# Kernel optimization log

Measured on AMD Instinct MI355X. Metric: run time of the kernel, lower is better.

Reference implementation:

```python
"""Two-layer hybrid decoder trunk (interleaved + parallel head groups).

Layer 0 (even): RMSNorm -> one combined input projection partitioned into
  gated linear attention (GLA, chunked) heads and forgetting-attention (FoX) heads
  -> concat -> one output projection -> residual; RMSNorm -> SwiGLU -> residual.
Layer 1 (odd): RMSNorm -> one combined input projection partitioned into
  Griffin RG-LRU channel blocks (short conv + real-gated recurrence, GeLU gate branch)
  and stick-breaking attention heads -> concat -> one output projection -> residual;
  RMSNorm -> SwiGLU -> residual.
Final RMSNorm.
Input x: (BATCH, SEQ, D_MODEL) float32. Output: (BATCH, SEQ, D_MODEL).
No positional encoding anywhere: order enters only through causal decays / recurrence.
"""
import jax, jax.numpy as jnp
from jax import lax
import numpy as np

D_MODEL = 4096
BATCH = 4
SEQ = 2048
DEPTH = 2

MIX_WIDTH = D_MODEL
EPS = 1e-6
Q_BLOCK = 128
GLA_HEADS = 4
GLA_DK = D_MODEL // 16
GLA_DV = D_MODEL // 8
GLA_QK = GLA_HEADS * GLA_DK
GLA_V = GLA_HEADS * GLA_DV
GLA_GATE_RANK = 16
GLA_GATE_TAU = 16.0
GLA_CHUNK = 64
FOX_HEAD_DIM = 128
FOX_W = MIX_WIDTH // 2
FOX_HEADS = FOX_W // FOX_HEAD_DIM
RG_WIDTH = MIX_WIDTH // 2
RG_BLOCK = 256
RG_BLOCKS = RG_WIDTH // RG_BLOCK
RG_CONV = 4
RG_C = 8.0
SB_HEAD_DIM = 128
SB_W = MIX_WIDTH // 2
SB_HEADS = SB_W // SB_HEAD_DIM
D_FF = -(-8 * D_MODEL // (3 * 256)) * 256
N_EVEN = (DEPTH + 1) // 2
N_ODD = DEPTH // 2
AB_SIZES = (GLA_QK, GLA_QK, GLA_V, GLA_V, GLA_GATE_RANK, FOX_W, FOX_W, FOX_W, FOX_HEADS)
CD_SIZES = (RG_WIDTH, RG_WIDTH, SB_W, SB_W, SB_W)
AB_IN = sum(AB_SIZES)
CD_IN = sum(CD_SIZES)
AB_OUT = GLA_V + FOX_W
CD_OUT = RG_WIDTH + SB_W


def rmsnorm(x, g):
    xf = x.astype(jnp.float32)
    y = xf * lax.rsqrt(jnp.mean(xf * xf, axis=-1, keepdims=True) + EPS)
    return (y * g.astype(jnp.float32)).astype(x.dtype)


def split_cols(t, sizes):
    idx = [int(v) for v in np.cumsum(sizes)[:-1]]
    return jnp.split(t, idx, axis=-1)


def gla_chunked(q, k, v, log_a):
    B, S, H, K = q.shape
    V = v.shape[-1]
    n = S // GLA_CHUNK

    def to_chunks(t):
        return t.reshape(B, n, GLA_CHUNK, H, t.shape[-1]).transpose(1, 0, 3, 2, 4).astype(jnp.float32)

    qc, kc, vc, ac = to_chunks(q), to_chunks(k), to_chunks(v), to_chunks(log_a)
    bc = jnp.cumsum(ac, axis=-2)
    causal = jnp.tril(jnp.ones((GLA_CHUNK, GLA_CHUNK), bool))

    def step(state, inp):
        qi, ki, vi, bi = inp
        inter = jnp.einsum('bhtk,bhkv->bhtv', qi * jnp.exp(bi), state)
        diff = bi[:, :, :, None, :] - bi[:, :, None, :, :]
        decay = jnp.exp(jnp.where(causal[:, :, None], diff, -jnp.inf))
        scores = jnp.einsum('bhtk,bhsk,bhtsk->bhts', qi, ki, decay)
        intra = jnp.einsum('bhts,bhsv->bhtv', scores, vi)
        b_last = bi[:, :, -1:, :]
        k_dec = ki * jnp.exp(b_last - bi)
        state = jnp.exp(b_last[:, :, 0, :])[..., None] * state + jnp.einsum('bhsk,bhsv->bhkv', k_dec, vi)
        return state, inter + intra

    state0 = jnp.zeros((B, H, K, V), jnp.float32)
    _, out = lax.scan(step, state0, (qc, kc, vc, bc))
    return out.transpose(1, 0, 3, 2, 4).reshape(B, S, H, V)


def forgetting_attention(q, k, v, log_f):
    B, S, H, Dh = q.shape
    n = S // Q_BLOCK
    c = jnp.cumsum(log_f.astype(jnp.float32), axis=1).transpose(0, 2, 1)
    qb = q.reshape(B, n, Q_BLOCK, H, Dh).transpose(1, 0, 2, 3, 4)
    cb = c.reshape(B, H, n, Q_BLOCK).transpose(2, 0, 1, 3)
    pos_k = jnp.arange(S)
    scale = Dh ** -0.5

    def block(args):
        qi, ci, i = args
        pos_q = i * Q_BLOCK + jnp.arange(Q_BLOCK)
        logits = (jnp.einsum('bqhd,bkhd->bhqk', qi, k).astype(jnp.float32) * scale
                  + ci[:, :, :, None] - c[:, :, None, :])
        logits = jnp.where(pos_k[None, :] <= pos_q[:, None], logits, -jnp.inf)
        p = jax.nn.softmax(logits, axis=-1)
        return jnp.einsum('bhqk,bkhd->bqhd', p.astype(v.dtype), v)

    out = lax.map(block, (qb, cb, jnp.arange(n)))
    return out.transpose(1, 0, 2, 3, 4).reshape(B, S, H, Dh)


def stick_breaking_attention(q, k, v):
    B, S, H, Dh = q.shape
    n = S // Q_BLOCK
    qb = q.reshape(B, n, Q_BLOCK, H, Dh).transpose(1, 0, 2, 3, 4)
    pos_k = jnp.arange(S)
    scale = Dh ** -0.5

    def block(args):
        qi, i = args
        pos_q = i * Q_BLOCK + jnp.arange(Q_BLOCK)
        mask = (pos_k[None, :] < pos_q[:, None])[None, None]
        z = jnp.einsum('bqhd,bkhd->bhqk', qi, k).astype(jnp.float32) * scale
        log_beta = jax.nn.log_sigmoid(z)
        log_1m = jnp.where(mask, jax.nn.log_sigmoid(-z), 0.0)
        suffix = lax.cumsum(log_1m, axis=3, reverse=True) - log_1m
        a = jnp.where(mask, jnp.exp(log_beta + suffix), 0.0)
        return jnp.einsum('bhqk,bkhd->bqhd', a.astype(v.dtype), v)

    out = lax.map(block, (qb, jnp.arange(n)))
    return out.transpose(1, 0, 2, 3, 4).reshape(B, S, H, Dh)


def rg_lru_branch(xb, conv_w, conv_b, w_x, b_x, w_a, b_a, lam):
    B, S, W = xb.shape
    xc = lax.conv_general_dilated(xb, conv_w[:, None, :].astype(xb.dtype), window_strides=(1,),
                                  padding=[(RG_CONV - 1, 0)], dimension_numbers=('NWC', 'WIO', 'NWC'),
                                  feature_group_count=W) + conv_b
    xg = xc.reshape(B, S, RG_BLOCKS, RG_BLOCK)
    gate_x = jax.nn.sigmoid(jnp.einsum('bsgi,gij->bsgj', xg, w_x).reshape(B, S, W) + b_x)
    gate_a = jax.nn.sigmoid(jnp.einsum('bsgi,gij->bsgj', xg, w_a).reshape(B, S, W) + b_a)
    log_a = -RG_C * gate_a.astype(jnp.float32) * jax.nn.softplus(-lam.astype(jnp.float32))
    a = jnp.exp(log_a)
    u = jnp.sqrt(-jnp.expm1(2.0 * log_a)) * (gate_x * xc).astype(jnp.float32)

    def combine(left, right):
        a_l, b_l = left
        a_r, b_r = right
        return a_l * a_r, a_r * b_l + b_r

    _, h = lax.associative_scan(combine, (a, u), axis=1)
    return h.astype(xb.dtype)


def even_mixer(u, w_in, gla_w_gate_up, gla_b_gate, gla_norm, fox_b_f, w_out):
    B, S, _ = u.shape
    proj = u @ w_in
    gq, gk, gv, gg, glr, fq, fk, fv, ff = split_cols(proj, AB_SIZES)
    gq = gq.reshape(B, S, GLA_HEADS, GLA_DK) * (GLA_DK ** -0.5)
    gk = gk.reshape(B, S, GLA_HEADS, GLA_DK)
    gv = gv.reshape(B, S, GLA_HEADS, GLA_DV)
    log_alpha = jax.nn.log_sigmoid((glr @ gla_w_gate_up + gla_b_gate).astype(jnp.float32)) / GLA_GATE_TAU
    log_alpha = log_alpha.reshape(B, S, GLA_HEADS, GLA_DK)
    o_gla = gla_chunked(gq, gk, gv, log_alpha).astype(u.dtype)
    o_gla = rmsnorm(o_gla, gla_norm) * jax.nn.silu(gg.reshape(B, S, GLA_HEADS, GLA_DV))
    o_gla = o_gla.reshape(B, S, GLA_V)
    fq = fq.reshape(B, S, FOX_HEADS, FOX_HEAD_DIM)
    fk = fk.reshape(B, S, FOX_HEADS, FOX_HEAD_DIM)
    fv = fv.reshape(B, S, FOX_HEADS, FOX_HEAD_DIM)
    log_f = jax.nn.log_sigmoid((ff + fox_b_f).astype(jnp.float32))
    o_fox = forgetting_attention(fq, fk, fv, log_f).reshape(B, S, FOX_W)
    return jnp.concatenate([o_gla, o_fox], axis=-1) @ w_out


def odd_mixer(u, w_in, conv_w, conv_b, w_x, b_x, w_a, b_a, lam, w_out):
    B, S, _ = u.shape
    proj = u @ w_in
    ry, rx, sq, sk, sv = split_cols(proj, CD_SIZES)
    o_rg = rg_lru_branch(rx, conv_w, conv_b, w_x, b_x, w_a, b_a, lam) * jax.nn.gelu(ry)
    sq = sq.reshape(B, S, SB_HEADS, SB_HEAD_DIM)
    sk = sk.reshape(B, S, SB_HEADS, SB_HEAD_DIM)
    sv = sv.reshape(B, S, SB_HEADS, SB_HEAD_DIM)
    o_sb = stick_breaking_attention(sq, sk, sv).reshape(B, S, SB_W)
    return jnp.concatenate([o_rg, o_sb], axis=-1) @ w_out


def swiglu(u, w_gate, w_up, w_down):
    return (jax.nn.silu(u @ w_gate) * (u @ w_up)) @ w_down


def setup_inputs(seed: int = 0) -> dict:
    key = jax.random.key(seed)
    ks = jax.random.split(key, 24)
    f32 = jnp.float32

    def nrm(k, shape, fan_in):
        return jax.random.normal(k, shape, f32) * (fan_in ** -0.5)

    def gain(k, shape):
        return 1.0 + 0.02 * jax.random.normal(k, shape, f32)

    def small(k, shape):
        return 0.01 * jax.random.normal(k, shape, f32)

    u = jax.random.uniform(ks[21], (N_ODD, RG_WIDTH), f32, minval=0.9, maxval=0.999)
    p = u ** (1.0 / RG_C)
    rg_lambda = jnp.log(p) - jnp.log1p(-p)
    return {
        'x': jax.random.normal(ks[0], (BATCH, SEQ, D_MODEL), f32),
        'norm_mix': gain(ks[1], (DEPTH, D_MODEL)),
        'norm_ffn': gain(ks[2], (DEPTH, D_MODEL)),
        'ffn_w_gate': nrm(ks[3], (DEPTH, D_MODEL, D_FF), D_MODEL),
        'ffn_w_up': nrm(ks[4], (DEPTH, D_MODEL, D_FF), D_MODEL),
        'ffn_w_down': nrm(ks[5], (DEPTH, D_FF, D_MODEL), D_FF),
        'ab_w_in': nrm(ks[6], (N_EVEN, D_MODEL, AB_IN), D_MODEL),
        'gla_w_gate_up': nrm(ks[7], (N_EVEN, GLA_GATE_RANK, GLA_QK), GLA_GATE_RANK),
        'gla_b_gate': small(ks[8], (N_EVEN, GLA_QK)),
        'gla_norm': gain(ks[9], (N_EVEN, GLA_DV)),
        'fox_b_f': 3.0 + 0.5 * jax.random.normal(ks[10], (N_EVEN, FOX_HEADS), f32),
        'ab_w_out': nrm(ks[11], (N_EVEN, AB_OUT, D_MODEL), AB_OUT),
        'cd_w_in': nrm(ks[12], (N_ODD, D_MODEL, CD_IN), D_MODEL),
        'rg_conv_w': nrm(ks[13], (N_ODD, RG_CONV, RG_WIDTH), RG_CONV),
        'rg_conv_b': small(ks[14], (N_ODD, RG_WIDTH)),
        'rg_w_x': nrm(ks[15], (N_ODD, RG_BLOCKS, RG_BLOCK, RG_BLOCK), RG_BLOCK),
        'rg_b_x': small(ks[16], (N_ODD, RG_WIDTH)),
        'rg_w_a': nrm(ks[17], (N_ODD, RG_BLOCKS, RG_BLOCK, RG_BLOCK), RG_BLOCK),
        'rg_b_a': small(ks[18], (N_ODD, RG_WIDTH)),
        'rg_lambda': rg_lambda,
        'cd_w_out': nrm(ks[19], (N_ODD, CD_OUT, D_MODEL), CD_OUT),
        'final_norm': gain(ks[20], (D_MODEL,)),
    }


def reference(x, norm_mix, norm_ffn, ffn_w_gate, ffn_w_up, ffn_w_down, ab_w_in, gla_w_gate_up,
              gla_b_gate, gla_norm, fox_b_f, ab_w_out, cd_w_in, rg_conv_w, rg_conv_b, rg_w_x,
              rg_b_x, rg_w_a, rg_b_a, rg_lambda, cd_w_out, final_norm):
    h = x
    for layer in range(DEPTH):
        i = layer // 2
        u = rmsnorm(h, norm_mix[layer])
        if layer % 2 == 0:
            h = h + even_mixer(u, ab_w_in[i], gla_w_gate_up[i], gla_b_gate[i], gla_norm[i],
                               fox_b_f[i], ab_w_out[i])
        else:
            h = h + odd_mixer(u, cd_w_in[i], rg_conv_w[i], rg_conv_b[i], rg_w_x[i], rg_b_x[i],
                              rg_w_a[i], rg_b_a[i], rg_lambda[i], cd_w_out[i])
        u = rmsnorm(h, norm_ffn[layer])
        h = h + swiglu(u, ffn_w_gate[layer], ffn_w_up[layer], ffn_w_down[layer])
    return rmsnorm(h, final_norm)
```

## Files before the change

kernel.hip:

```cpp
#include <hip/hip_runtime.h>
#include <cstdio>
#include <cstdint>

#define LAS __attribute__((address_space(3)))
#define GAS __attribute__((address_space(1)))
typedef unsigned short bf16_t;
typedef short bf16x8 __attribute__((ext_vector_type(8)));
typedef short s16x4 __attribute__((ext_vector_type(4)));
typedef float f32x4 __attribute__((ext_vector_type(4)));
typedef float f32x2 __attribute__((ext_vector_type(2)));
typedef float f32x16 __attribute__((ext_vector_type(16)));
typedef unsigned u32x4 __attribute__((ext_vector_type(4)));
typedef unsigned u32x2 __attribute__((ext_vector_type(2)));

constexpr int DM = 4096, NB = 4, SEQ = 2048, MTOK = NB * SEQ;
constexpr int DFF = 11008;
constexpr int AB_MAIN = 12288;
constexpr int AB_IN = 12320, CD_IN = 10240;
constexpr int PJ_GQ = 0, PJ_GK = 1024, PJ_GV = 2048, PJ_GG = 4096, PJ_FQ = 6144, PJ_FK = 8192, PJ_FV = 10240;
constexpr int PJ_RY = 0, PJ_RX = 2048, PJ_SQ = 4096, PJ_SK = 6144, PJ_SV = 8192;
constexpr float EPS = 1e-6f;

__device__ __forceinline__ unsigned cvt_pk_bf16(float lo, float hi) { unsigned r; asm volatile("v_cvt_pk_bf16_f32 %0, %1, %2" : "=v"(r) : "v"(lo), "v"(hi)); return r; }
__device__ __forceinline__ float bf2f(bf16_t v) { return __uint_as_float(((unsigned)v) << 16); }
__device__ __forceinline__ float bflo(unsigned w) { return __uint_as_float(w << 16); }
__device__ __forceinline__ float bfhi(unsigned w) { return __uint_as_float(w & 0xffff0000u); }
__device__ __forceinline__ bf16_t f2bf(float f) { return (bf16_t)(cvt_pk_bf16(f, 0.f) & 0xffffu); }
__device__ __forceinline__ int crow(int r, int hi) { return (r & 3) + 8 * (r >> 2) + 4 * hi; }
__device__ __forceinline__ bf16x8 pack8(float a0, float a1, float a2, float a3, float a4, float a5, float a6, float a7) {
    u32x4 w = {cvt_pk_bf16(a0, a1), cvt_pk_bf16(a2, a3), cvt_pk_bf16(a4, a5), cvt_pk_bf16(a6, a7)}; return __builtin_bit_cast(bf16x8, w); }
__device__ __forceinline__ float wave_sum(float v) {
#pragma unroll
    for (int o = 1; o < 64; o <<= 1) v += __shfl_xor(v, o);
    return v; }
__device__ __forceinline__ float log_sigmoid_acc(float x) { return fminf(x, 0.f) - log1pf(expf(-fabsf(x))); }
#define LDS_WAIT() asm volatile("s_waitcnt lgkmcnt(0)" ::: "memory")
#define VM_WAIT() asm volatile("s_waitcnt vmcnt(0)" ::: "memory")
#define MFMA32(a, b, c) __builtin_amdgcn_mfma_f32_32x32x16_bf16((a), (b), (c), 0, 0, 0)
typedef LAS const char* lds_cptr;
__device__ __forceinline__ s16x4 vtr(lds_cptr p) { return __builtin_bit_cast(s16x4, __builtin_amdgcn_ds_read_tr16_b64_v4i16((LAS s16x4*)p)); }
__device__ __forceinline__ bf16x8 cat4(s16x4 lo, s16x4 hi) { bf16x8 r; r[0] = lo[0]; r[1] = lo[1]; r[2] = lo[2]; r[3] = lo[3]; r[4] = hi[0]; r[5] = hi[1]; r[6] = hi[2]; r[7] = hi[3]; return r; }

namespace pg8 {
#define PG8_LAS __attribute__((address_space(3)))
typedef unsigned short bf16_t;
typedef short bf16x8 __attribute__((ext_vector_type(8)));
typedef float f32x4 __attribute__((ext_vector_type(4)));
typedef unsigned u32x4 __attribute__((ext_vector_type(4)));
constexpr int BM = 256, BK = 64, HALF = 128, HTB = HALF * BK * 2  , STAGE_BYTES = 8 * HTB, NXCD = 8, WGM = 8;

__host__ __device__ __forceinline__ int lds_byte(int r, int c) { const int st = (r >> 4) * 2 + (c >> 5), rr = r & 15, cc = c & 31, ob = rr * 64 + cc * 2; return st * 1024 + (ob ^ (((ob >> 9) & 1) << 5)); }
__host__ __device__ __forceinline__ void stage_rc(int b, int& R, int& C) { const int st = b / 1024, sb = b % 1024, swz = sb ^ (((sb >> 9) & 1) << 5); R = (st >> 1) * 16 + swz / 64; C = (st & 1) * 32 + (swz % 64) / 2; }
__host__ __device__ __forceinline__ int perm32(int rho) { const int n = rho >> 4, i = rho & 15; return 8 * (i >> 2) + 4 * n + (i & 3); }

struct Unit { int pm, pn; };
struct Gemm { const bf16_t* A; const bf16_t* Bt; int M, N, K; };

struct StaticOrder {
    int nM, nN, nwg, G, c;
    __host__ __device__ void init(int M, int N, int G_, int c_) { nM = M / BM; nN = N / BM; nwg = nM * nN; G = G_; c = c_; }
    __host__ __device__ bool next(int i, Unit& u) const {
        const long L = (long)i * G + c; if (L >= nwg) return false;
        int wgid = (int)L; { const int q = nwg / NXCD, r = nwg % NXCD, xcd = wgid % NXCD, off = wgid / NXCD; wgid = (xcd < r ? xcd * (q + 1) : r * (q + 1) + (xcd - r) * q) + off; }
        const int nig = WGM * nN, gid = wgid / nig, fm = gid * WGM, gsz = (nM - fm) < WGM ? (nM - fm) : WGM;
        u.pm = fm + ((wgid % nig) % gsz); u.pn = (wgid % nig) / gsz; return true;
    }
    __device__ __forceinline__ void a_ready(const Unit&) const {}
    __device__ __forceinline__ void done(const Unit&) const {}
};
__device__ __forceinline__ unsigned cvt_pk_bf16(float lo, float hi) { unsigned r; asm volatile("v_cvt_pk_bf16_f32 %0, %1, %2" : "=v"(r) : "v"(lo), "v"(hi)); return r; }
constexpr float RMS_EPS = 1e-6f, RMS_INV_D = 1.0f / 4096.0f, SSQ_FIX = 16777216.0f, SSQ_UNFIX = 1.0f / 16777216.0f;
typedef unsigned long long ssq_t;
__device__ __forceinline__ float ssq_rstd(const ssq_t* ssq, int row) { return __builtin_amdgcn_rsqf((float)ssq[row] * (SSQ_UNFIX * RMS_INV_D) + RMS_EPS); }

template <bool SCALE> struct EpiBf16 {
    static constexpr bool PERM = true, AFTER_DRAIN = false;
    bf16_t* O; int ldc; const ssq_t* ssq;
    __device__ __forceinline__ void operator()(const f32x4 (&acc)[2][2][4][2], const Unit& u, int wr, int wc, int fr, int fq) const {
        const int row0 = u.pm * BM + wr * 64 + fr, col0 = u.pn * BM + wc * 32 + 8 * fq;
#pragma unroll
        for (int ai = 0; ai < 2; ++ai)
#pragma unroll
            for (int m = 0; m < 4; ++m) { const int row = row0 + ai * HALF + m * 16; bf16_t* rowp = O + (size_t)row * ldc + col0;
                float rs = 1.0f; if (SCALE) rs = ssq_rstd(ssq, row);
#pragma unroll
                for (int bj = 0; bj < 2; ++bj) { const f32x4 v0 = acc[ai][bj][m][0] * rs, v1 = acc[ai][bj][m][1] * rs;
                    u32x4 w; w.x = cvt_pk_bf16(v0[0], v0[1]); w.y = cvt_pk_bf16(v0[2], v0[3]); w.z = cvt_pk_bf16(v1[0], v1[1]); w.w = cvt_pk_bf16(v1[2], v1[3]);
                    *(u32x4*)(rowp + bj * HALF) = w; } }
    }
};
template <bool BASE_F32> struct EpiRes {
    static constexpr bool PERM = true, AFTER_DRAIN = false;
    const void* base; bf16_t* out; int ldc; ssq_t* ssq;
    __device__ __forceinline__ void operator()(const f32x4 (&acc)[2][2][4][2], const Unit& u, int wr, int wc, int fr, int fq) const {
        const int row0 = u.pm * BM + wr * 64 + fr, col0 = u.pn * BM + wc * 32 + 8 * fq;
#pragma unroll
        for (int ai = 0; ai < 2; ++ai)
#pragma unroll
            for (int m = 0; m < 4; ++m) { const int row = row0 + ai * HALF + m * 16; const size_t off = (size_t)row * ldc + col0; float q = 0.f;
#pragma unroll
                for (int bj = 0; bj < 2; ++bj) { f32x4 v0 = acc[ai][bj][m][0], v1 = acc[ai][bj][m][1];
                    if (BASE_F32) { const float* bp = (const float*)base + off + bj * HALF; v0 += *(const f32x4*)bp; v1 += *(const f32x4*)(bp + 4); }
                    else { const u32x4 r = *(const u32x4*)((const bf16_t*)base + off + bj * HALF);
                        v0 += (f32x4){__uint_as_float(r.x << 16), __uint_as_float(r.x & 0xffff0000u), __uint_as_float(r.y << 16), __uint_as_float(r.y & 0xffff0000u)};
                        v1 += (f32x4){__uint_as_float(r.z << 16), __uint_as_float(r.z & 0xffff0000u), __uint_as_float(r.w << 16), __uint_as_float(r.w & 0xffff0000u)}; }
                    q += ((v0[0] * v0[0] + v0[1] * v0[1]) + (v0[2] * v0[2] + v0[3] * v0[3])) + ((v1[0] * v1[0] + v1[1] * v1[1]) + (v1[2] * v1[2] + v1[3] * v1[3]));
                    u32x4 w; w.x = cvt_pk_bf16(v0[0], v0[1]); w.y = cvt_pk_bf16(v0[2], v0[3]); w.z = cvt_pk_bf16(v1[0], v1[1]); w.w = cvt_pk_bf16(v1[2], v1[3]);
                    *(u32x4*)(out + off + bj * HALF) = w; }
                q += __shfl_xor(q, 16); q += __shfl_xor(q, 32);
                if (fq == 0) atomicAdd(ssq + row, (ssq_t)(q * SSQ_FIX + 0.5f));
                asm volatile("" ::: "memory"); }
    }
};
struct EpiSwiGLU {
    static constexpr bool PERM = true, AFTER_DRAIN = false;
    bf16_t* O; int ldc; const ssq_t* ssq;
    __device__ __forceinline__ void operator()(const f32x4 (&acc)[2][2][4][2], const Unit& u, int wr, int wc, int fr, int fq) const {
        const int row0 = u.pm * BM + wr * 64 + fr, col0 = u.pn * HALF + wc * 32 + 8 * fq;
#pragma unroll
        for (int ai = 0; ai < 2; ++ai)
#pragma unroll
            for (int m = 0; m < 4; ++m) { const int row = row0 + ai * HALF + m * 16; bf16_t* rowp = O + (size_t)row * ldc + col0; float a[8];
                const float rs = ssq_rstd(ssq, row);
#pragma unroll
                for (int n = 0; n < 2; ++n)
#pragma unroll
                    for (int i = 0; i < 4; ++i) { const float g = acc[ai][0][m][n][i] * rs, up = acc[ai][1][m][n][i] * rs; a[4 * n + i] = g * up * __builtin_amdgcn_rcpf(1.0f + __expf(-g)); }
                u32x4 w; w.x = cvt_pk_bf16(a[0], a[1]); w.y = cvt_pk_bf16(a[2], a[3]); w.z = cvt_pk_bf16(a[4], a[5]); w.w = cvt_pk_bf16(a[6], a[7]);
                *(u32x4*)rowp = w; }
    }
};

template <class Epi, class Sched, bool ALIGN_EPI = false, bool SP2 = false>
__device__ __forceinline__ void gemm_phase(PG8_LAS unsigned char* lds, const Gemm g, const Sched& S, const Epi& E) {
    const int tid = threadIdx.x, wid = __builtin_amdgcn_readfirstlane(tid >> 6), lane = tid & 63, wr = wid >> 2, wc = wid & 3, fr = lane & 15, fq = lane >> 4;
    const int K = g.K, nt = K / BK;
    unsigned voffA[2], voffB[2];
#pragma unroll
    for (int i = 0; i < 2; ++i) { int R, C; stage_rc(tid * 16 + i * 8192, R, C); const int Rb = Epi::PERM ? ((R & ~31) + perm32(R & 31)) : R;
        voffA[i] = (unsigned)(R * K + C) * 2u; voffB[i] = (unsigned)(Rb * K + C) * 2u; }
    const size_t kstep = (size_t)(BK * 2);
    const size_t hstep = (size_t)HALF * K * 2;
    const size_t tstep = 2 * hstep;
    const unsigned ldsw = (unsigned)wid * 1024u;
    const int aoff = lds_byte(wr * 64 + fr, fq * 8), boff = lds_byte(wc * 32 + fr, fq * 8);
#define PG8_SA(b, h) (((b) * 2 + (h)) * HTB)
#define PG8_SB(b, h) ((4 + (b) * 2 + (h)) * HTB)
#define PG8_STAGE(bufoff, gbase, voff) do { _Pragma("unroll") for (int _i = 0; _i < 2; ++_i) \
        __builtin_amdgcn_global_load_lds((const unsigned*)((const char*)(gbase) + (voff)[_i]), (PG8_LAS unsigned*)(lds + (bufoff) + ldsw + _i * 8192), 16, 0, 0); } while (0)
#define PG8_LDA(dst, b, h) do { _Pragma("unroll") for (int m = 0; m < 4; ++m) _Pragma("unroll") for (int k = 0; k < 2; ++k) dst[m][k] = *(const PG8_LAS bf16x8*)(lds + PG8_SA(b, h) + aoff + m * 2048 + k * 1024); } while (0)
#define PG8_LDB(dst, b, h) do { _Pragma("unroll") for (int n = 0; n < 2; ++n) _Pragma("unroll") for (int k = 0; k < 2; ++k) dst[n][k] = *(const PG8_LAS bf16x8*)(lds + PG8_SB(b, h) + boff + n * 2048 + k * 1024); } while (0)
#define PG8_MMA(ai, bj, At, Bt) do { __builtin_amdgcn_s_setprio(1); _Pragma("unroll") for (int m = 0; m < 4; ++m) _Pragma("unroll") for (int n = 0; n < 2; ++n) _Pragma("unroll") for (int k = 0; k < 2; ++k) \
        acc[ai][bj][m][n] = __builtin_amdgcn_mfma_f32_16x16x32_bf16(Bt[n][k], At[m][k], acc[ai][bj][m][n], 0, 0, 0); __builtin_amdgcn_s_setprio(0); } while (0)
#define PG8_WAIT_V(n) asm volatile("s_waitcnt vmcnt(" #n ")" ::: "memory")
#define PG8_WAIT_L(n) asm volatile("s_waitcnt lgkmcnt(" #n ")" ::: "memory")
#define PG8_BAR __builtin_amdgcn_s_barrier()
#define PG8_SCHED __builtin_amdgcn_sched_barrier(0)
    Unit cur, nxt; int ui = 0;
    if (!S.next(0, cur)) return;
    f32x4 acc[2][2][4][2];
#pragma unroll
    for (int a = 0; a < 2; ++a)
#pragma unroll
        for (int b = 0; b < 2; ++b)
#pragma unroll
            for (int m = 0; m < 4; ++m)
#pragma unroll
                for (int n = 0; n < 2; ++n) acc[a][b][m][n] = (f32x4){0.f, 0.f, 0.f, 0.f};
    bf16x8 At[4][2], B0[2][2], B1[2][2];
    const char* cA = (const char*)g.A + (size_t)cur.pm * tstep; const char* cB = (const char*)g.Bt + (size_t)cur.pn * tstep;
    S.a_ready(cur);
    if constexpr (SP2) {
        PG8_STAGE(PG8_SB(0, 0), cB, voffB); PG8_STAGE(PG8_SB(0, 1), cB + hstep, voffB); PG8_STAGE(PG8_SA(0, 0), cA, voffA); PG8_STAGE(PG8_SA(0, 1), cA + hstep, voffA);
        if (wr == 1) PG8_BAR;
        PG8_WAIT_V(2); PG8_BAR;
        PG8_STAGE(PG8_SB(1, 0), cB + kstep, voffB); PG8_STAGE(PG8_SA(1, 0), cA + kstep, voffA); PG8_STAGE(PG8_SB(1, 1), cB + hstep + kstep, voffB);
        PG8_WAIT_V(6); PG8_BAR;
    } else {
        PG8_STAGE(PG8_SB(0, 0), cB, voffB); PG8_STAGE(PG8_SA(0, 0), cA, voffA); PG8_STAGE(PG8_SB(0, 1), cB + hstep, voffB); PG8_STAGE(PG8_SA(0, 1), cA + hstep, voffA);
        if (wr == 1) PG8_BAR;
        PG8_WAIT_V(4); PG8_BAR;
        PG8_STAGE(PG8_SB(1, 0), cB + kstep, voffB); PG8_STAGE(PG8_SA(1, 0), cA + kstep, voffA); PG8_STAGE(PG8_SB(1, 1), cB + hstep + kstep, voffB);
        PG8_WAIT_V(6); PG8_BAR;
    }
    for (;;) {
        const bool has_next = S.next(ui + 1, nxt);
        const char* nA = has_next ? (const char*)g.A + (size_t)nxt.pm * tstep : cA; const char* nB = has_next ? (const char*)g.Bt + (size_t)nxt.pn * tstep : cB;
        for (int t = 0; t < nt; t += 2) {
            const bool last = (t == nt - 2);
            const char* a1 = cA + (size_t)(t + 1) * kstep;
            const char* a2 = last ? nA : cA + (size_t)(t + 2) * kstep; const char* b2 = last ? nB : cB + (size_t)(t + 2) * kstep;
            const char* a3 = a2 + kstep; const char* b3 = b2 + kstep;
            if (last && has_next) S.a_ready(nxt);
            if constexpr (SP2) {
            PG8_LDB(B0, 0, 0); PG8_LDB(B1, 0, 1); PG8_SCHED; PG8_LDA(At, 0, 0); PG8_STAGE(PG8_SA(1, 1), a1 + hstep, voffA);
            PG8_WAIT_V(8); PG8_WAIT_L(0); PG8_BAR; PG8_MMA(0, 0, At, B0); PG8_MMA(0, 1, At, B1); PG8_BAR; PG8_SCHED;
            PG8_LDA(At, 0, 1); PG8_STAGE(PG8_SB(0, 0), b2, voffB); PG8_STAGE(PG8_SB(0, 1), b2 + hstep, voffB); PG8_STAGE(PG8_SA(0, 0), a2, voffA);
            PG8_WAIT_V(8); PG8_WAIT_L(0); PG8_BAR; PG8_MMA(1, 0, At, B0); PG8_MMA(1, 1, At, B1); PG8_BAR; PG8_SCHED;
            PG8_LDB(B0, 1, 0); PG8_LDB(B1, 1, 1); PG8_SCHED; PG8_LDA(At, 1, 0); PG8_STAGE(PG8_SA(0, 1), a2 + hstep, voffA);
            PG8_WAIT_V(8); PG8_WAIT_L(0); PG8_BAR; PG8_MMA(0, 0, At, B0); PG8_MMA(0, 1, At, B1); PG8_BAR; PG8_SCHED;
            PG8_LDA(At, 1, 1); PG8_STAGE(PG8_SB(1, 0), b3, voffB); PG8_STAGE(PG8_SB(1, 1), b3 + hstep, voffB); PG8_STAGE(PG8_SA(1, 0), a3, voffA);
            PG8_WAIT_V(8); PG8_WAIT_L(0); PG8_BAR; PG8_MMA(1, 0, At, B0); PG8_MMA(1, 1, At, B1); PG8_BAR; PG8_SCHED;
            } else {
            PG8_LDB(B0, 0, 0); PG8_SCHED; PG8_LDA(At, 0, 0); PG8_STAGE(PG8_SA(1, 1), a1 + hstep, voffA);
            PG8_WAIT_L(8); PG8_BAR; PG8_WAIT_L(0); PG8_MMA(0, 0, At, B0); PG8_BAR; PG8_SCHED;
            PG8_LDB(B1, 0, 1); PG8_STAGE(PG8_SB(0, 0), b2, voffB);
            PG8_BAR; PG8_WAIT_L(0); PG8_MMA(0, 1, At, B1); PG8_BAR;
            PG8_LDA(At, 0, 1); PG8_STAGE(PG8_SA(0, 0), a2, voffA);
            PG8_BAR; PG8_WAIT_L(0); PG8_MMA(1, 0, At, B0); PG8_BAR; PG8_SCHED;
            PG8_STAGE(PG8_SB(0, 1), b2 + hstep, voffB);
            PG8_WAIT_V(6); PG8_BAR; PG8_MMA(1, 1, At, B1); PG8_BAR;
            PG8_LDB(B0, 1, 0); PG8_SCHED; PG8_LDA(At, 1, 0); PG8_STAGE(PG8_SA(0, 1), a2 + hstep, voffA);
            PG8_WAIT_L(8); PG8_BAR; PG8_WAIT_L(0); PG8_MMA(0, 0, At, B0); PG8_BAR; PG8_SCHED;
            PG8_LDB(B1, 1, 1); PG8_STAGE(PG8_SB(1, 0), b3, voffB);
            PG8_BAR; PG8_WAIT_L(0); PG8_MMA(0, 1, At, B1); PG8_BAR;
            PG8_LDA(At, 1, 1); PG8_STAGE(PG8_SA(1, 0), a3, voffA);
            PG8_BAR; PG8_WAIT_L(0); PG8_MMA(1, 0, At, B0); PG8_BAR; PG8_SCHED;
            PG8_STAGE(PG8_SB(1, 1), b3 + hstep, voffB);
            PG8_WAIT_V(6); PG8_BAR; PG8_MMA(1, 1, At, B1); PG8_BAR;
            }
        }
        if constexpr (ALIGN_EPI) { if (wr == 0) PG8_BAR; }
        if constexpr (!Epi::AFTER_DRAIN) { E(acc, cur, wr, wc, fr, fq); S.done(cur); }
        if (!has_next) break;
#pragma unroll
        for (int a = 0; a < 2; ++a)
#pragma unroll
            for (int b = 0; b < 2; ++b)
#pragma unroll
                for (int m = 0; m < 4; ++m)
#pragma unroll
                    for (int n = 0; n < 2; ++n) acc[a][b][m][n] = (f32x4){0.f, 0.f, 0.f, 0.f};
        cur = nxt; cA = nA; cB = nB; ++ui;
        if constexpr (ALIGN_EPI) { if (wr == 1) PG8_BAR; }
    }
    PG8_WAIT_V(0);
    if constexpr (!ALIGN_EPI) { if (wr == 0) PG8_BAR; }
    PG8_BAR;
    if constexpr (Epi::AFTER_DRAIN) { E.fused(acc, cur, wr, wc, fr, fq, lds, wid, lane); S.done(cur); }
#undef PG8_SA
#undef PG8_SB
#undef PG8_STAGE
#undef PG8_LDA
#undef PG8_LDB
#undef PG8_MMA
#undef PG8_WAIT_V
#undef PG8_WAIT_L
#undef PG8_BAR
#undef PG8_SCHED
}
}
#define XB_TMO      128
#define XB_XCNT(j)  (256  + 64 * (j))
#define XB_XSUB(j)  (1280 + 64 * (j))
#define XB_XGEN(j)  (2304 + 64 * (j))
#define XB_TOP      3328
#define XB_TOPGEN   3392
#define XCD_BAR_WORDS 3456
#define XB_SPIN_CAP (1u << 18)

__device__ __forceinline__ unsigned xb_ld(unsigned* p)              { return __hip_atomic_load(p, __ATOMIC_RELAXED, __HIP_MEMORY_SCOPE_AGENT); }
__device__ __forceinline__ unsigned xb_add(unsigned* p, unsigned v) { return __hip_atomic_fetch_add(p, v, __ATOMIC_RELAXED, __HIP_MEMORY_SCOPE_AGENT); }
__device__ __forceinline__ unsigned xb_xcc_id() { return (unsigned)__builtin_amdgcn_s_getreg((3 << 11) | 20) & 0xFu; }
#define XB_SPIN(cond, bar) do { unsigned _sp = 0; while (cond) { __builtin_amdgcn_s_sleep(1); \
    if ((++_sp & 255u) == 0u) { if (xb_ld(&(bar)[XB_TMO])) break; if (_sp > XB_SPIN_CAP) { atomicAdd(&(bar)[XB_TMO], 1u); break; } } } } while (0)

struct XcdBarrier {
    unsigned* bar; unsigned x;
    volatile LAS unsigned* st;
};

__device__ __forceinline__ XcdBarrier xcd_barrier_post(unsigned* bar, volatile LAS unsigned* st) {
    XcdBarrier b; b.bar = bar; b.x = xb_xcc_id(); b.st = st;
    if (threadIdx.x == 0) (void)xb_add(&bar[XB_XCNT(b.x)], 1u);
    return b;
}
__device__ __forceinline__ void xcd_barrier_complete(unsigned* bar, unsigned x, unsigned& nloc, unsigned& nx) {
    const unsigned G = gridDim.x * gridDim.y * gridDim.z;
    unsigned sum, cnt, mine, sp = 0u;
    for (;;) {
        sum = 0u; cnt = 0u; mine = 0u;
#pragma unroll
        for (unsigned j = 0; j < 16; ++j) { const unsigned c = xb_ld(&bar[XB_XCNT(j)]); sum += c; cnt += (c > 0u) ? 1u : 0u; mine = (j == x) ? c : mine; }
        if (sum == G) break;
        __builtin_amdgcn_s_sleep(1);
        if ((++sp & 255u) == 0u) { if (xb_ld(&bar[XB_TMO])) break; if (sp > XB_SPIN_CAP) { atomicAdd(&bar[XB_TMO], 1u); break; } }
    }
    nloc = mine > 0u ? mine : 1u; nx = cnt > 0u ? cnt : 1u;
}

__device__ __forceinline__ void xcd_barrier(const XcdBarrier& b) {
    asm volatile("s_waitcnt vmcnt(0)" ::: "memory");
    __syncthreads();
    if (threadIdx.x == 0) {
        unsigned* bar = b.bar;
        __builtin_amdgcn_s_waitcnt(0);
        unsigned nloc = b.st[0], nx = b.st[1];
        if (nloc == 0u) { xcd_barrier_complete(bar, b.x, nloc, nx); b.st[0] = nloc; b.st[1] = nx; }
        const unsigned old = xb_add(&bar[XB_XSUB(b.x)], 1u);
        const unsigned gen = old / nloc;
        if (old + 1u == (gen + 1u) * nloc) {
            __builtin_amdgcn_fence(__ATOMIC_RELEASE, "agent");
            asm volatile("s_waitcnt vmcnt(0)" ::: "memory");
            const unsigned og = xb_add(&bar[XB_TOP], 1u);
            const unsigned tg = og / nx;
            if (og + 1u == (tg + 1u) * nx) xb_add(&bar[XB_TOPGEN], 1u);
            else XB_SPIN(xb_ld(&bar[XB_TOPGEN]) == tg, bar);
            __builtin_amdgcn_fence(__ATOMIC_ACQUIRE, "agent");
            xb_add(&bar[XB_XGEN(b.x)], 1u);
            asm volatile("s_waitcnt vmcnt(0)" ::: "memory");
        } else {
            XB_SPIN(xb_ld(&bar[XB_XGEN(b.x)]) == gen, bar);
            __builtin_amdgcn_fence(__ATOMIC_ACQUIRE, "agent");
            asm volatile("s_waitcnt vmcnt(0)" ::: "memory");
        }
    }
    __syncthreads();
}
constexpr size_t MiB = 1u << 20;
constexpr size_t WS_CTL = 0, CTL_ZERO_BYTES = 1 * MiB;
constexpr size_t WS_WAB_IN = 1 * MiB, WS_WAB_OUT = 97 * MiB, WS_WGU0 = 129 * MiB, WS_WDN0 = 301 * MiB, WS_WCD_IN = 387 * MiB, WS_WCD_OUT = 467 * MiB, WS_WGU1 = 499 * MiB, WS_WDN1 = 671 * MiB;
constexpr size_t WS_WSMALL = 757 * MiB, WS_WRG = 758 * MiB;
constexpr size_t WS_U = 760 * MiB, WS_PROJ = 824 * MiB, WS_O = 1016 * MiB, WS_H = 1080 * MiB;
constexpr size_t WS_ACT = WS_PROJ;
constexpr size_t WS_SMALL32 = 1208 * MiB, WS_CF = 1209 * MiB, WS_QT = 1210 * MiB, WS_KDT = 1226 * MiB, WS_PM = 1242 * MiB, WS_GDEC = 1246 * MiB, WS_ORAW = 1247 * MiB, WS_SSQ = 1311 * MiB;
constexpr size_t WS_END = 1313 * MiB;
constexpr int CW_BAR = 4096, CW_SSQ = 131072;

constexpr int RING_BYTES = 131072;
constexpr int LDSCTL_OFF = RING_BYTES, MISC_OFF = LDSCTL_OFF + 320;
constexpr int LDS_BYTES = 147456;
constexpr int NWAVES = 8, NTHR = 512;

struct Params {
    const float *x, *norm_mix, *norm_ffn, *ffn_w_gate, *ffn_w_up, *ffn_w_down, *ab_w_in, *gla_w_gate_up, *gla_b_gate, *gla_norm, *fox_b_f, *ab_w_out,
                *cd_w_in, *rg_conv_w, *rg_conv_b, *rg_w_x, *rg_b_x, *rg_w_a, *rg_b_a, *rg_lambda, *cd_w_out, *final_norm;
    float* out; unsigned char* ws; int ph_lo, ph_hi;
};

__device__ __forceinline__ void tr_item(const float* W, int ldn, int K, int n_src0, bf16_t* WT, int row_dst0, LAS float* scr, int kb, int lane, const float* gain = nullptr) {
    const int k0 = 64 * kb, c = lane & 7;
    f32x4 g0 = {1.f, 1.f, 1.f, 1.f}, g1 = {1.f, 1.f, 1.f, 1.f};
    if (gain) { g0 = *(const f32x4*)(gain + k0 + 8 * c); g1 = *(const f32x4*)(gain + k0 + 8 * c + 4); }
#pragma unroll 8
    for (int i = 0; i < 32; ++i) { const int kk = 2 * i + (lane >> 5); scr[kk * 33 + (lane & 31)] = W[(size_t)(k0 + kk) * ldn + n_src0 + (lane & 31)]; }
    LDS_WAIT(); asm volatile("" ::: "memory");
#pragma unroll
    for (int j = 0; j < 4; ++j) { const int n = (lane >> 3) + 8 * j; const LAS float* s = scr + (8 * c) * 33 + n;
        u32x4 o; o.x = cvt_pk_bf16(s[0 * 33] * g0.x, s[1 * 33] * g0.y); o.y = cvt_pk_bf16(s[2 * 33] * g0.z, s[3 * 33] * g0.w); o.z = cvt_pk_bf16(s[4 * 33] * g1.x, s[5 * 33] * g1.y); o.w = cvt_pk_bf16(s[6 * 33] * g1.z, s[7 * 33] * g1.w);
        *(u32x4*)(WT + (size_t)(row_dst0 + n) * K + k0 + 8 * c) = o; }
    LDS_WAIT(); asm volatile("" ::: "memory");
}
#define TR_JOB(W_, ldn_, K_, nsrc0_, ncols_, WT_, rdst0_, gain_) { constexpr int nnb_ = (ncols_) / 32, nit_ = ((K_) / 64) * nnb_; \
    if (r < nit_) { const int kb_ = r / nnb_, nb_ = r % nnb_; tr_item((W_), (ldn_), (K_), (nsrc0_) + 32 * nb_, (WT_), (rdst0_) + 32 * nb_, scr, kb_, lane, (gain_)); continue; } r -= nit_; }
#define TR_JOB_GU(W_, WT_, off_, gain_) { constexpr int nnb_ = DFF / 32, nit_ = (DM / 64) * nnb_; \
    if (r < nit_) { const int kb_ = r / nnb_, nb_ = r % nnb_, c0_ = 32 * nb_; tr_item((W_), DFF, DM, c0_, (WT_), 256 * (c0_ / 128) + (c0_ % 128) + (off_), scr, kb_, lane, (gain_)); continue; } r -= nit_; }

__device__ __forceinline__ void rms_row_bf16(const float* xrow, const float* g, bf16_t* orow, int lane) {
    const f32x4* xr = (const f32x4*)xrow + lane; const f32x4* gr = (const f32x4*)g + lane;
    f32x4 v[16]; float s = 0.f;
#pragma unroll
    for (int j = 0; j < 16; ++j) { v[j] = xr[64 * j]; s += (v[j].x * v[j].x + v[j].y * v[j].y) + (v[j].z * v[j].z + v[j].w * v[j].w); }
    const float rstd = 1.0f / sqrtf(wave_sum(s) * (1.0f / DM) + EPS);
    u32x2* o8 = (u32x2*)orow + lane;
#pragma unroll
    for (int j = 0; j < 16; ++j) { const f32x4 gg = gr[64 * j]; u32x2 w; w.x = cvt_pk_bf16(v[j].x * rstd * gg.x, v[j].y * rstd * gg.y); w.y = cvt_pk_bf16(v[j].z * rstd * gg.z, v[j].w * rstd * gg.w); o8[64 * j] = w; }
}
__device__ __forceinline__ void rms_row_f32(const float* xrow, const float* g, float* orow, int lane) {
    const f32x4* xr = (const f32x4*)xrow + lane; const f32x4* gr = (const f32x4*)g + lane;
    f32x4 v[16]; float s = 0.f;
#pragma unroll
    for (int j = 0; j < 16; ++j) { v[j] = xr[64 * j]; s += (v[j].x * v[j].x + v[j].y * v[j].y) + (v[j].z * v[j].z + v[j].w * v[j].w); }
    const float rstd = 1.0f / sqrtf(wave_sum(s) * (1.0f / DM) + EPS);
    f32x4* o = (f32x4*)orow + lane;
#pragma unroll
    for (int j = 0; j < 16; ++j) { const f32x4 gg = gr[64 * j]; o[64 * j] = v[j] * rstd * gg; }
}
__device__ __forceinline__ void phase_final_norm(const bf16_t* Hb, const unsigned long long* ssq, const float* g, float* out, int gw, int ngw, int lane) {
    for (int m = gw; m < MTOK; m += ngw) { const float rstd = 1.0f / sqrtf((float)ssq[m] * (1.0f / 16777216.0f) * (1.0f / DM) + EPS);
        const u32x4* xr = (const u32x4*)(Hb + (size_t)m * DM) + lane; f32x4* o = (f32x4*)(out + (size_t)m * DM); const f32x4* gr = (const f32x4*)g;
#pragma unroll
        for (int j = 0; j < 8; ++j) { const u32x4 r = xr[64 * j]; const int c4 = 2 * (64 * j + lane);
            const f32x4 g0 = gr[c4], g1 = gr[c4 + 1];
            o[c4] = (f32x4){bflo(r.x) * rstd * g0.x, bfhi(r.x) * rstd * g0.y, bflo(r.y) * rstd * g0.z, bfhi(r.y) * rstd * g0.w};
            o[c4 + 1] = (f32x4){bflo(r.z) * rstd * g1.x, bfhi(r.z) * rstd * g1.y, bflo(r.w) * rstd * g1.z, bfhi(r.w) * rstd * g1.w}; } }
}
__device__ __forceinline__ void phase_rms_bf16(const float* src, const float* g, bf16_t* dst, int gw, int ngw, int lane) {
    for (int m = gw; m < MTOK; m += ngw) rms_row_bf16(src + (size_t)m * DM, g, dst + (size_t)m * DM, lane);
}

__device__ __forceinline__ void phase_p0(const Params& p, LAS unsigned char* lds, int gw, int ngw, int wave, int lane) {
    unsigned char* ws = p.ws;
    LAS float* scr = (LAS float*)(lds + wave * 8704);
    bf16_t* WAB_IN = (bf16_t*)(ws + WS_WAB_IN); bf16_t* WAB_OUT = (bf16_t*)(ws + WS_WAB_OUT); bf16_t* WGU0 = (bf16_t*)(ws + WS_WGU0); bf16_t* WDN0 = (bf16_t*)(ws + WS_WDN0);
    bf16_t* WCD_IN = (bf16_t*)(ws + WS_WCD_IN); bf16_t* WCD_OUT = (bf16_t*)(ws + WS_WCD_OUT); bf16_t* WGU1 = (bf16_t*)(ws + WS_WGU1); bf16_t* WDN1 = (bf16_t*)(ws + WS_WDN1);
    bf16_t* WRG = (bf16_t*)(ws + WS_WRG);
    constexpr int I_AB = (DM / 64) * (6144 / 32), I_SQ = (DM / 64) * (DM / 32), I_CD = (DM / 64) * (CD_IN / 32), I_GU = (DM / 64) * (DFF / 32), I_DN = (DFF / 64) * (DM / 32), I_RG = 16 * (256 / 64) * (256 / 32);
    constexpr int NITEMS = 2 * I_AB + 2 * I_SQ + I_CD + 4 * I_GU + 2 * I_DN + I_RG;
    for (int it = gw; it < NITEMS; it += ngw) {
        int r = it;
        TR_JOB(p.ab_w_in, AB_IN, DM, 0, 6144, WAB_IN, 0, nullptr)
        TR_JOB(p.ab_w_in, AB_IN, DM, 6160, 6144, WAB_IN, 6144, nullptr)
        TR_JOB(p.ab_w_out, DM, DM, 0, DM, WAB_OUT, 0, nullptr)
        TR_JOB_GU(p.ffn_w_gate, WGU0, 0, p.norm_ffn)
        TR_JOB_GU(p.ffn_w_up, WGU0, 128, p.norm_ffn)
        TR_JOB(p.ffn_w_down, DM, DFF, 0, DM, WDN0, 0, nullptr)
        TR_JOB(p.cd_w_in, CD_IN, DM, 0, CD_IN, WCD_IN, 0, p.norm_mix + DM)
        TR_JOB(p.cd_w_out, DM, DM, 0, DM, WCD_OUT, 0, nullptr)
        TR_JOB_GU(p.ffn_w_gate + (size_t)DM * DFF, WGU1, 0, p.norm_ffn + DM)
        TR_JOB_GU(p.ffn_w_up + (size_t)DM * DFF, WGU1, 128, p.norm_ffn + DM)
        TR_JOB(p.ffn_w_down + (size_t)DFF * DM, DM, DFF, 0, DM, WDN1, 0, nullptr)
        {
            const int mat = r / 32, rr = r % 32, kb_ = rr / 8, nb_ = rr % 8;
            const float* W = (mat < 8 ? p.rg_w_x : p.rg_w_a) + (size_t)(mat & 7) * 65536;
            tr_item(W, 256, 256, 32 * nb_, WRG + (size_t)mat * 65536, 32 * nb_, scr, kb_, lane);
        }
    }
    { bf16_t* WS_ = (bf16_t*)(ws + WS_WSMALL);
      for (int i = gw * 64 + lane; i < 32 * DM; i += ngw * 64) { const int c = i & 31, k = i >> 5; const int sc = c < 16 ? 6144 + c : 12304 + (c - 16);
          WS_[(size_t)c * DM + k] = f2bf(p.ab_w_in[(size_t)k * AB_IN + sc]); } }
    phase_rms_bf16(p.x, p.norm_mix, (bf16_t*)(ws + WS_U), gw, ngw, lane);
}

__device__ __forceinline__ void phase_small32(const Params& p, LAS unsigned char* lds, int wave, int lane) {
    const bf16_t* U = (const bf16_t*)(p.ws + WS_U); const bf16_t* WS_ = (const bf16_t*)(p.ws + WS_WSMALL); float* S32 = (float*)(p.ws + WS_SMALL32);
    LAS float* red = (LAS float*)lds;
    const int h = lane >> 5, c = lane & 31;
    for (int unit = blockIdx.x; unit < MTOK / 32; unit += gridDim.x) {
        const int row0 = unit * 32, kbase = wave * 512;
        f32x16 acc; for (int i = 0; i < 16; ++i) acc[i] = 0.f;
        const bf16_t* ap = U + (size_t)(row0 + c) * DM + kbase + 8 * h; const bf16_t* bp = WS_ + (size_t)c * DM + kbase + 8 * h;
#pragma unroll 8
        for (int s = 0; s < 32; ++s) { const bf16x8 a = *(const bf16x8*)(ap + 16 * s), b = *(const bf16x8*)(bp + 16 * s); acc = MFMA32(a, b, acc); }
#pragma unroll
        for (int r = 0; r < 16; ++r) red[(wave * 32 + crow(r, h)) * 33 + c] = acc[r];
        __syncthreads();
        for (int i = threadIdx.x; i < 1024; i += NTHR) { const int t = i >> 5, cc = i & 31; float s = 0.f;
#pragma unroll
            for (int w = 0; w < 8; ++w) s += red[(w * 32 + t) * 33 + cc];
            S32[(size_t)(row0 + t) * 32 + cc] = s; }
        __syncthreads();
    }
}

__device__ __forceinline__ void phase_fox_cumsum(const Params& p, int gw, int ngw, int lane) {
    const float* S32 = (const float*)(p.ws + WS_SMALL32); float* CF = (float*)(p.ws + WS_CF);
    for (int u = gw; u < NB * 16; u += ngw) { const int b = u >> 4, hd = u & 15; const float bias = p.fox_b_f[hd];
        float v[32]; float run = 0.f;
#pragma unroll
        for (int i = 0; i < 32; ++i) { const int t = 32 * lane + i; run += log_sigmoid_acc(S32[(size_t)(b * SEQ + t) * 32 + 16 + hd] + bias); v[i] = run; }
        float incl = run;
#pragma unroll
        for (int o = 1; o < 64; o <<= 1) { const float t = __shfl_up(incl, o); if (lane >= o) incl += t; }
        const float off = incl - run;
#pragma unroll
        for (int i = 0; i < 32; ++i) CF[(size_t)u * SEQ + 32 * lane + i] = v[i] + off;
    }
}

constexpr int GP_PITCH = 528;
__device__ __forceinline__ void phase_gla_pre(const Params& p, LAS unsigned char* lds, int wave, int lane) {
    const unsigned char* ws = p.ws;
    const bf16_t* PROJ = (const bf16_t*)(ws + WS_PROJ); const float* S32 = (const float*)(ws + WS_SMALL32);
    bf16_t* QT = (bf16_t*)(ws + WS_QT); bf16_t* KDT = (bf16_t*)(ws + WS_KDT); bf16_t* PM = (bf16_t*)(ws + WS_PM); float* GDEC = (float*)(ws + WS_GDEC);
    LAS float* G = (LAS float*)lds;
    LAS float* TOT = (LAS float*)(lds + 4096);
    LAS unsigned char* QTl = lds + 8192;
    LAS unsigned char* KTl = lds + 8192 + 64 * GP_PITCH;
    const int tid = threadIdx.x, k = tid & 255, th = tid >> 8, h = lane >> 5;
    for (int unit = blockIdx.x; unit < NB * 4 * 32; unit += gridDim.x) {
        const int b = unit >> 7, hd = (unit >> 5) & 3, c = unit & 31, R0 = b * SEQ + 64 * c;
        for (int i = tid; i < 1024; i += NTHR) G[i] = S32[(size_t)(R0 + (i >> 4)) * 32 + (i & 15)];
        float w[16];
#pragma unroll
        for (int r = 0; r < 16; ++r) w[r] = p.gla_w_gate_up[r * 1024 + hd * 256 + k];
        const float bias = p.gla_b_gate[hd * 256 + k];
        __syncthreads();
        float bc[32]; float run = 0.f;
#pragma unroll
        for (int tt = 0; tt < 32; ++tt) { const LAS f32x4* g4 = (const LAS f32x4*)(G + (32 * th + tt) * 16); float xx = bias;
#pragma unroll
            for (int q4 = 0; q4 < 4; ++q4) { const f32x4 gv = g4[q4]; xx += gv.x * w[4 * q4] + gv.y * w[4 * q4 + 1] + gv.z * w[4 * q4 + 2] + gv.w * w[4 * q4 + 3]; }
            run += log_sigmoid_acc(xx) * (1.0f / 16.0f); bc[tt] = run; }
        TOT[th * 256 + k] = run;
        __syncthreads();
        const float t0 = TOT[k], t1 = TOT[256 + k], blast = t0 + t1, boff = th ? t0 : 0.f;
        if (th == 0) GDEC[(size_t)unit * 256 + k] = expf(blast);
        const bf16_t* qp = PROJ + (size_t)(R0 + 32 * th) * AB_MAIN + PJ_GQ + hd * 256 + k; const bf16_t* kp = PROJ + (size_t)(R0 + 32 * th) * AB_MAIN + PJ_GK + hd * 256 + k;
        bf16_t* qto = QT + (size_t)(R0 + 32 * th) * 1024 + hd * 256 + k;
        bf16_t* kdo = KDT + ((size_t)unit * 256 + k) * 64 + 32 * th;
#pragma unroll
        for (int t8 = 0; t8 < 4; ++t8) { float kd[8];
#pragma unroll
            for (int i = 0; i < 8; ++i) { const int tt = 8 * t8 + i; const float bb = bc[tt] + boff;
                const float qv = bf2f(qp[(size_t)tt * AB_MAIN]), kv = bf2f(kp[(size_t)tt * AB_MAIN]);
                const float qt = qv * 0.0625f * expf(bb), kt = kv * expf(-bb); kd[i] = kv * expf(blast - bb);
                const bf16_t qb = f2bf(qt);
                *(LAS bf16_t*)(QTl + (32 * th + tt) * GP_PITCH + 2 * k) = qb; *(LAS bf16_t*)(KTl + (32 * th + tt) * GP_PITCH + 2 * k) = f2bf(kt);
                qto[(size_t)tt * 1024] = qb; }
            u32x4 o; o.x = cvt_pk_bf16(kd[0], kd[1]); o.y = cvt_pk_bf16(kd[2], kd[3]); o.z = cvt_pk_bf16(kd[4], kd[5]); o.w = cvt_pk_bf16(kd[6], kd[7]);
            *(u32x4*)(kdo + 8 * t8) = o; }
        __syncthreads();
        if (wave < 4) { const int ti = wave & 1, si = wave >> 1;
            f32x16 acc; for (int i = 0; i < 16; ++i) acc[i] = 0.f;
            const LAS unsigned char* ap = QTl + (32 * ti + (lane & 31)) * GP_PITCH + 16 * h; const LAS unsigned char* bp = KTl + (32 * si + (lane & 31)) * GP_PITCH + 16 * h;
#pragma unroll
            for (int s = 0; s < 16; ++s) { const bf16x8 a = *(const LAS bf16x8*)(ap + 32 * s), bb = *(const LAS bf16x8*)(bp + 32 * s); acc = MFMA32(a, bb, acc); }
            const int sc = 32 * si + (lane & 31);
#pragma unroll
            for (int r = 0; r < 16; ++r) { const int t = 32 * ti + crow(r, h); PM[(size_t)unit * 4096 + t * 64 + sc] = f2bf(sc <= t ? acc[r] : 0.f); }
        }
        __syncthreads();
    }
}

constexpr int VT_PITCH = 144;
__device__ __forceinline__ void phase_gla_seq(const Params& p, LAS unsigned char* lds, int wave, int lane) {
    const unsigned char* ws = p.ws;
    const bf16_t* PROJ = (const bf16_t*)(ws + WS_PROJ); const bf16_t* QT = (const bf16_t*)(ws + WS_QT); const bf16_t* KDT = (const bf16_t*)(ws + WS_KDT); const bf16_t* PM = (const bf16_t*)(ws + WS_PM);
    const float* GDEC = (const float*)(ws + WS_GDEC); float* ORAW = (float*)(p.ws + WS_ORAW); float* SSQ = (float*)(p.ws + WS_SSQ);
    LAS float* RED = (LAS float*)lds;
    LAS unsigned char* VT = lds + 65536;
    const int tid = threadIdx.x, h = lane >> 5, l31 = lane & 31;
    for (int unit = blockIdx.x; unit < NB * 4 * 16; unit += gridDim.x) {
        const int b = unit >> 6, hd = (unit >> 4) & 3, vs = unit & 15, v0 = 32 * vs;
        f32x16 S; for (int i = 0; i < 16; ++i) S[i] = 0.f;
        for (int c = 0; c < 32; ++c) {
            const int R0 = b * SEQ + 64 * c, cu = (b * 4 + hd) * 32 + c;
            LAS unsigned char* vt = VT + (c & 1) * (32 * VT_PITCH);
            { const int s = tid >> 3, v4 = (tid & 7) * 4; const u32x2 raw = *(const u32x2*)(PROJ + (size_t)(R0 + s) * AB_MAIN + PJ_GV + hd * 512 + v0 + v4);
              *(LAS bf16_t*)(vt + (v4 + 0) * VT_PITCH + 2 * s) = (bf16_t)(raw.x & 0xffffu); *(LAS bf16_t*)(vt + (v4 + 1) * VT_PITCH + 2 * s) = (bf16_t)(raw.x >> 16);
              *(LAS bf16_t*)(vt + (v4 + 2) * VT_PITCH + 2 * s) = (bf16_t)(raw.y & 0xffffu); *(LAS bf16_t*)(vt + (v4 + 3) * VT_PITCH + 2 * s) = (bf16_t)(raw.y >> 16); }
            bf16x8 qa[2][2];
#pragma unroll
            for (int ti = 0; ti < 2; ++ti)
#pragma unroll
                for (int s2 = 0; s2 < 2; ++s2) { const bf16_t* q = QT + (size_t)(R0 + 32 * ti + l31) * 1024 + hd * 256 + 32 * wave + 16 * s2 + 4 * h;
                    const s16x4 lo = *(const s16x4*)q, hi = *(const s16x4*)(q + 8); qa[ti][s2] = cat4(lo, hi); }
            bf16x8 kda[4];
#pragma unroll
            for (int ss = 0; ss < 4; ++ss) kda[ss] = *(const bf16x8*)(KDT + ((size_t)cu * 256 + 32 * wave + l31) * 64 + 16 * ss + 8 * h);
            const int tip = wave & 1, ssp = wave >> 1;
            const bf16x8 pa = *(const bf16x8*)(PM + (size_t)cu * 4096 + (32 * tip + l31) * 64 + 16 * ssp + 8 * h);
            f32x4 gd[4];
#pragma unroll
            for (int g = 0; g < 4; ++g) gd[g] = *(const f32x4*)(GDEC + (size_t)cu * 256 + 32 * wave + 8 * g + 4 * h);
            __syncthreads();
            f32x16 oacc[2];
#pragma unroll
            for (int ti = 0; ti < 2; ++ti) for (int i = 0; i < 16; ++i) oacc[ti][i] = 0.f;
            const bf16x8 sb0 = pack8(S[0], S[1], S[2], S[3], S[4], S[5], S[6], S[7]), sb1 = pack8(S[8], S[9], S[10], S[11], S[12], S[13], S[14], S[15]);
#pragma unroll
            for (int ti = 0; ti < 2; ++ti) { oacc[ti] = MFMA32(qa[ti][0], sb0, oacc[ti]); oacc[ti] = MFMA32(qa[ti][1], sb1, oacc[ti]); }
            bf16x8 vb[4];
#pragma unroll
            for (int ss = 0; ss < 4; ++ss) vb[ss] = *(const LAS bf16x8*)(vt + l31 * VT_PITCH + 32 * ss + 16 * h);
            { const bf16x8 vbp = ssp == 0 ? vb[0] : ssp == 1 ? vb[1] : ssp == 2 ? vb[2] : vb[3];
              if (tip == 0) oacc[0] = MFMA32(pa, vbp, oacc[0]); else oacc[1] = MFMA32(pa, vbp, oacc[1]); }
#pragma unroll
            for (int r = 0; r < 16; ++r) S[r] *= gd[r >> 2][r & 3];
#pragma unroll
            for (int ss = 0; ss < 4; ++ss) S = MFMA32(kda[ss], vb[ss], S);
#pragma unroll
            for (int ti = 0; ti < 2; ++ti)
#pragma unroll
                for (int r = 0; r < 16; ++r) RED[(wave * 64 + 32 * ti + crow(r, h)) * 32 + l31] = oacc[ti][r];
            __syncthreads();
            { const int t = tid >> 3, v4 = (tid & 7) * 4; f32x4 o = {0.f, 0.f, 0.f, 0.f};
#pragma unroll
              for (int w = 0; w < 8; ++w) o += *(const LAS f32x4*)(RED + (w * 64 + t) * 32 + v4);
              *(f32x4*)(ORAW + (size_t)(R0 + t) * 2048 + hd * 512 + v0 + v4) = o;
              float q = (o.x * o.x + o.y * o.y) + (o.z * o.z + o.w * o.w);
              q += __shfl_xor(q, 1); q += __shfl_xor(q, 2); q += __shfl_xor(q, 4);
              if ((tid & 7) == 0) SSQ[(size_t)(R0 + t) * 64 + hd * 16 + vs] = q; }
        }
        __syncthreads();
    }
}

__device__ __forceinline__ void phase_gla_post(const Params& p, int gw, int ngw, int lane) {
    const bf16_t* PROJ = (const bf16_t*)(p.ws + WS_PROJ); const float* ORAW = (const float*)(p.ws + WS_ORAW); const float* SSQ = (const float*)(p.ws + WS_SSQ); bf16_t* O = (bf16_t*)(p.ws + WS_O);
    const f32x4 gn0 = *(const f32x4*)(p.gla_norm + 8 * lane), gn1 = *(const f32x4*)(p.gla_norm + 8 * lane + 4);
    for (int u = gw; u < MTOK * 4; u += ngw) { const int row = u >> 2, hd = u & 3;
        float ss = 0.f;
#pragma unroll
        for (int i = 0; i < 4; ++i) { const f32x4 s4 = *(const f32x4*)(SSQ + (size_t)row * 64 + hd * 16 + 4 * i); ss += (s4.x + s4.y) + (s4.z + s4.w); }
        const float rstd = 1.0f / sqrtf(ss * (1.0f / 512.0f) + EPS);
        const f32x4 o0 = *(const f32x4*)(ORAW + (size_t)row * 2048 + hd * 512 + 8 * lane), o1 = *(const f32x4*)(ORAW + (size_t)row * 2048 + hd * 512 + 8 * lane + 4);
        const u32x4 gr = *(const u32x4*)(PROJ + (size_t)row * AB_MAIN + PJ_GG + hd * 512 + 8 * lane);
        float g[8] = {bflo(gr.x), bfhi(gr.x), bflo(gr.y), bfhi(gr.y), bflo(gr.z), bfhi(gr.z), bflo(gr.w), bfhi(gr.w)};
        float o[8] = {o0.x * gn0.x, o0.y * gn0.y, o0.z * gn0.z, o0.w * gn0.w, o1.x * gn1.x, o1.y * gn1.y, o1.z * gn1.z, o1.w * gn1.w};
#pragma unroll
        for (int i = 0; i < 8; ++i) o[i] = o[i] * rstd * g[i] / (1.0f + __expf(-g[i]));
        u32x4 w; w.x = cvt_pk_bf16(o[0], o[1]); w.y = cvt_pk_bf16(o[2], o[3]); w.z = cvt_pk_bf16(o[4], o[5]); w.w = cvt_pk_bf16(o[6], o[7]);
        *(u32x4*)(O + (size_t)row * DM + hd * 512 + 8 * lane) = w; }
}

constexpr int AK_PITCH = 272, AV_PITCH = 320;
constexpr int AK_BYTES = 64 * AK_PITCH, AV_BYTES = 64 * AV_PITCH;
constexpr int A_KOFF = 0, A_VOFF = 2 * AK_BYTES, A_COFF = A_VOFF + 2 * AV_BYTES;
constexpr float ATT_SCALE = 0.08838834764831845f;
constexpr float LOG2E = 1.4426950408889634f;

struct AttnIO { const bf16_t* Q; const bf16_t* K; const bf16_t* V; int ld; bf16_t* O; int ldo; };

__device__ __forceinline__ void attn_stage_load(const AttnIO& io, size_t rowbase, int hd, int key0, u32x4 (&kr)[2], u32x4 (&vr)[2], int tid) {
#pragma unroll
    for (int i = 0; i < 2; ++i) { const int idx = tid + NTHR * i, r = idx >> 4, ch = idx & 15; const size_t off = (rowbase + key0 + r) * (size_t)io.ld + hd * 128 + ch * 8;
        kr[i] = *(const u32x4*)(io.K + off); vr[i] = *(const u32x4*)(io.V + off); }
}
__device__ __forceinline__ void attn_stage_store(LAS unsigned char* lds, int buf, const u32x4 (&kr)[2], const u32x4 (&vr)[2], int tid) {
#pragma unroll
    for (int i = 0; i < 2; ++i) { const int idx = tid + NTHR * i, r = idx >> 4, ch = idx & 15;
        *(LAS u32x4*)(lds + A_KOFF + buf * AK_BYTES + r * AK_PITCH + ch * 16) = kr[i]; *(LAS u32x4*)(lds + A_VOFF + buf * AV_BYTES + r * AV_PITCH + ch * 16) = vr[i]; }
}
__device__ __forceinline__ void attn_qk(LAS unsigned char* lds, int buf, const bf16x8 (&qf)[8], f32x16& s0, f32x16& s1, int lane) {
    const LAS unsigned char* kp = lds + A_KOFF + buf * AK_BYTES + (lane & 31) * AK_PITCH + (lane >> 5) * 16;
    for (int i = 0; i < 16; ++i) { s0[i] = 0.f; s1[i] = 0.f; }
#pragma unroll
    for (int s = 0; s < 8; ++s) { const bf16x8 a0 = *(const LAS bf16x8*)(kp + 32 * s), a1 = *(const LAS bf16x8*)(kp + 32 * AK_PITCH + 32 * s);
        s0 = MFMA32(a0, qf[s], s0); s1 = MFMA32(a1, qf[s], s1); }
}
__device__ __forceinline__ void attn_pv(LAS unsigned char* lds, int buf, const f32x16& p0, const f32x16& p1, f32x16 (&o)[4], int lane) {
    const lds_cptr vp = (lds_cptr)(lds + A_VOFF + buf * AV_BYTES + (4 * (lane >> 5) + ((lane & 15) >> 2)) * AV_PITCH + (((lane >> 4) & 1) * 16 + (lane & 3) * 4) * 2);
    const bf16x8 pf00 = pack8(p0[0], p0[1], p0[2], p0[3], p0[4], p0[5], p0[6], p0[7]), pf01 = pack8(p0[8], p0[9], p0[10], p0[11], p0[12], p0[13], p0[14], p0[15]);
    const bf16x8 pf10 = pack8(p1[0], p1[1], p1[2], p1[3], p1[4], p1[5], p1[6], p1[7]), pf11 = pack8(p1[8], p1[9], p1[10], p1[11], p1[12], p1[13], p1[14], p1[15]);
#pragma unroll
    for (int dt = 0; dt < 4; ++dt) {
        const bf16x8 a00 = cat4(vtr(vp + (0) * AV_PITCH + dt * 64), vtr(vp + (8) * AV_PITCH + dt * 64));
        const bf16x8 a01 = cat4(vtr(vp + (16) * AV_PITCH + dt * 64), vtr(vp + (24) * AV_PITCH + dt * 64));
        const bf16x8 a10 = cat4(vtr(vp + (32) * AV_PITCH + dt * 64), vtr(vp + (40) * AV_PITCH + dt * 64));
        const bf16x8 a11 = cat4(vtr(vp + (48) * AV_PITCH + dt * 64), vtr(vp + (56) * AV_PITCH + dt * 64));
        o[dt] = MFMA32(a00, pf00, o[dt]); o[dt] = MFMA32(a01, pf01, o[dt]); o[dt] = MFMA32(a10, pf10, o[dt]); o[dt] = MFMA32(a11, pf11, o[dt]);
    }
}
__device__ __forceinline__ void attn_store_o(const AttnIO& io, size_t row, int hd, const f32x16 (&o)[4], float scl, int lane) {
    bf16_t* op = io.O + row * (size_t)io.ldo + hd * 128 + 4 * (lane >> 5);
#pragma unroll
    for (int dt = 0; dt < 4; ++dt)
#pragma unroll
        for (int g = 0; g < 4; ++g) { u32x2 w; w.x = cvt_pk_bf16(o[dt][4 * g] * scl, o[dt][4 * g + 1] * scl); w.y = cvt_pk_bf16(o[dt][4 * g + 2] * scl, o[dt][4 * g + 3] * scl);
            *(u32x2*)(op + 32 * dt + 8 * g) = w; }
}

__device__ __forceinline__ void fox_unit(const AttnIO& io, const float* CF, LAS unsigned char* lds, int b, int hd, int qb, int wave, int lane) {
    const int tid = threadIdx.x, h = lane >> 5, l31 = lane & 31;
    const size_t rowbase = (size_t)b * SEQ; const int qpos = 256 * qb + 32 * wave + l31;
    const float* cf = CF + (size_t)(b * 16 + hd) * SEQ;
    bf16x8 qf[8];
#pragma unroll
    for (int s = 0; s < 8; ++s) qf[s] = *(const bf16x8*)(io.Q + (rowbase + qpos) * (size_t)io.ld + hd * 128 + 16 * s + 8 * h);
    const float cq = cf[qpos] * LOG2E;
    f32x16 o[4];
#pragma unroll
    for (int dt = 0; dt < 4; ++dt) for (int i = 0; i < 16; ++i) o[dt][i] = 0.f;
    float m = -1e30f, l = 0.f;
    const int ntiles = 4 * qb + 4;
    u32x4 kr[2], vr[2];
    LAS float* cks = (LAS float*)(lds + A_COFF);
    attn_stage_load(io, rowbase, hd, 0, kr, vr, tid);
    attn_stage_store(lds, 0, kr, vr, tid);
    if (tid < 64) cks[tid] = cf[tid] * LOG2E;
    __syncthreads();
    for (int j = 0; j < ntiles; ++j) {
        const int buf = j & 1; const bool more = j + 1 < ntiles;
        float cnext = 0.f;
        if (more) { attn_stage_load(io, rowbase, hd, 64 * (j + 1), kr, vr, tid); if (tid < 64) cnext = cf[64 * (j + 1) + tid] * LOG2E; }
        if (64 * j <= 256 * qb + 32 * wave + 31) {
            f32x16 s0, s1; attn_qk(lds, buf, qf, s0, s1, lane);
            const LAS float* ck = cks + buf * 64;
            float mx = -__builtin_inff();
#pragma unroll
            for (int g = 0; g < 4; ++g) { const f32x4 c0 = *(const LAS f32x4*)(ck + 8 * g + 4 * h), c1 = *(const LAS f32x4*)(ck + 32 + 8 * g + 4 * h);
#pragma unroll
                for (int i = 0; i < 4; ++i) { const int r = 4 * g + i, key = 64 * j + 8 * g + 4 * h + i;
                    float y0 = s0[r] * (ATT_SCALE * LOG2E) + (cq - c0[i]), y1 = s1[r] * (ATT_SCALE * LOG2E) + (cq - c1[i]);
                    y0 = key <= qpos ? y0 : -__builtin_inff(); y1 = key + 32 <= qpos ? y1 : -__builtin_inff();
                    s0[r] = y0; s1[r] = y1; mx = fmaxf(mx, fmaxf(y0, y1)); } }
            mx = fmaxf(mx, __shfl_xor(mx, 32));
            const float mn = fmaxf(m, mx), alpha = __builtin_amdgcn_exp2f(m - mn); m = mn;
            float ps = 0.f;
#pragma unroll
            for (int r = 0; r < 16; ++r) { s0[r] = __builtin_amdgcn_exp2f(s0[r] - mn); s1[r] = __builtin_amdgcn_exp2f(s1[r] - mn); ps += s0[r] + s1[r]; }
            l = l * alpha + ps;
#pragma unroll
            for (int dt = 0; dt < 4; ++dt) for (int i = 0; i < 16; ++i) o[dt][i] *= alpha;
            attn_pv(lds, buf, s0, s1, o, lane);
        }
        if (more) { attn_stage_store(lds, buf ^ 1, kr, vr, tid); if (tid < 64) cks[(buf ^ 1) * 64 + tid] = cnext; }
        __syncthreads();
    }
    l += __shfl_xor(l, 32);
    attn_store_o(io, rowbase + qpos, hd, o, 1.0f / l, lane);
}

__device__ __forceinline__ void sb_subtile(f32x16& s, int keybase, int qpos, int h, float& R) {
    float lb[16], l1[16];
#pragma unroll
    for (int r = 0; r < 16; ++r) { const float z = s[r] * ATT_SCALE; const int key = keybase + crow(r, h);
        const float lp = __logf(1.0f + __expf(-fabsf(z)));
        lb[r] = fminf(z, 0.f) - lp; l1[r] = key < qpos ? lb[r] - z : 0.f; }
    float T[4], Tp[4];
#pragma unroll
    for (int g = 0; g < 4; ++g) { T[g] = (l1[4 * g] + l1[4 * g + 1]) + (l1[4 * g + 2] + l1[4 * g + 3]); Tp[g] = __shfl_xor(T[g], 32); }
    float run = R;
#pragma unroll
    for (int g = 3; g >= 0; --g) {
        const float off = h ? run : run + Tp[g];
        const float sf2 = l1[4 * g + 3], sf1 = sf2 + l1[4 * g + 2], sf0 = sf1 + l1[4 * g + 1];
        const float e3 = lb[4 * g + 3] + off, e2 = lb[4 * g + 2] + off + sf2, e1 = lb[4 * g + 1] + off + sf1, e0 = lb[4 * g] + off + sf0;
        const int key = keybase + 8 * g + 4 * h;
        s[4 * g + 3] = key + 3 < qpos ? __builtin_amdgcn_exp2f(e3 * LOG2E) : 0.f; s[4 * g + 2] = key + 2 < qpos ? __builtin_amdgcn_exp2f(e2 * LOG2E) : 0.f;
        s[4 * g + 1] = key + 1 < qpos ? __builtin_amdgcn_exp2f(e1 * LOG2E) : 0.f; s[4 * g] = key < qpos ? __builtin_amdgcn_exp2f(e0 * LOG2E) : 0.f;
        run += T[g] + Tp[g];
    }
    R = run;
}
__device__ __forceinline__ void sb_unit(const AttnIO& io, LAS unsigned char* lds, int b, int hd, int qb, int wave, int lane) {
    const int tid = threadIdx.x, h = lane >> 5, l31 = lane & 31;
    const size_t rowbase = (size_t)b * SEQ; const int qpos = 256 * qb + 32 * wave + l31;
    bf16x8 qf[8];
#pragma unroll
    for (int s = 0; s < 8; ++s) qf[s] = *(const bf16x8*)(io.Q + (rowbase + qpos) * (size_t)io.ld + hd * 128 + 16 * s + 8 * h);
    f32x16 o[4];
#pragma unroll
    for (int dt = 0; dt < 4; ++dt) for (int i = 0; i < 16; ++i) o[dt][i] = 0.f;
    float R = 0.f;
    const int ntiles = 4 * qb + 4;
    u32x4 kr[2], vr[2];
    attn_stage_load(io, rowbase, hd, 64 * (ntiles - 1), kr, vr, tid);
    attn_stage_store(lds, 0, kr, vr, tid);
    __syncthreads();
    for (int jj = 0; jj < ntiles; ++jj) {
        const int j = ntiles - 1 - jj, buf = jj & 1; const bool more = jj + 1 < ntiles;
        if (more) attn_stage_load(io, rowbase, hd, 64 * (j - 1), kr, vr, tid);
        if (64 * j < 256 * qb + 32 * wave + 31) {
            f32x16 s0, s1; attn_qk(lds, buf, qf, s0, s1, lane);
            sb_subtile(s1, 64 * j + 32, qpos, h, R);
            sb_subtile(s0, 64 * j, qpos, h, R);
            attn_pv(lds, buf, s0, s1, o, lane);
        }
        if (more) attn_stage_store(lds, buf ^ 1, kr, vr, tid);
        __syncthreads();
    }
    attn_store_o(io, rowbase + qpos, hd, o, 1.0f, lane);
}

constexpr int RG_XPITCH = 528;
constexpr int RG_XC = 0, RG_GX = 128 * RG_XPITCH, RG_GA = RG_GX + 128 * 32 * 4, RG_HB = RG_GA + 128 * 32 * 4, RG_CW = RG_HB + 128 * 32 * 4, RG_SPL = RG_CW + 5 * 256 * 4;
__device__ __forceinline__ float gelu_tanh(float x) { const float u = 0.7978845608028654f * (x + 0.044715f * x * x * x); const float e = __expf(2.0f * u); const float th = 1.0f - 2.0f * __builtin_amdgcn_rcpf(e + 1.0f); return 0.5f * x * (1.0f + th); }
__device__ __forceinline__ void rg_load_raw(const bf16_t* PROJ, size_t rowb, int T0, int tg, int cb, int cc, u32x4 (&raw)[11]) {
    const bf16_t* base = PROJ + (rowb + T0 + 8 * tg) * CD_IN + PJ_RX + cb + 8 * cc;
#pragma unroll
    for (int i = 0; i < 11; ++i) { const int t = T0 + 8 * tg - 3 + i; if (t >= 0) raw[i] = *(const u32x4*)(base + (ptrdiff_t)(i - 3) * CD_IN); else raw[i] = (u32x4){0u, 0u, 0u, 0u}; }
}
__device__ __forceinline__ void phase_rg(const Params& p, LAS unsigned char* lds, int wave, int lane) {
    const unsigned char* ws = p.ws;
    const bf16_t* PROJ = (const bf16_t*)(ws + WS_PROJ); const bf16_t* WRG = (const bf16_t*)(ws + WS_WRG); bf16_t* O = (bf16_t*)(p.ws + WS_O);
    const int tid = threadIdx.x, h = lane >> 5, l31 = lane & 31;
    LAS float* GX = (LAS float*)(lds + RG_GX); LAS float* GA = (LAS float*)(lds + RG_GA); LAS float* HB = (LAS float*)(lds + RG_HB); LAS float* CW = (LAS float*)(lds + RG_CW); LAS float* SPL = (LAS float*)(lds + RG_SPL);
    const int cc = tid & 31, tg = tid >> 5;
    const int et = tid >> 2, ej = (tid & 3) * 8;
    for (int unit = blockIdx.x; unit < NB * 8 * 8; unit += gridDim.x) {
        const int b = unit >> 6, g = (unit >> 3) & 7, js = unit & 7, cb = 256 * g, c0 = cb + 32 * js;
        const size_t rowb = (size_t)b * SEQ;
        const int gate = wave >> 2, ti = wave & 3;
        bf16x8 wf[16];
        { const bf16_t* wp = WRG + ((size_t)(gate * 8 + g) * 256 + 32 * js + l31) * 256 + 8 * h;
#pragma unroll
          for (int s = 0; s < 16; ++s) wf[s] = *(const bf16x8*)(wp + 16 * s); }
        const float gbias = (gate ? p.rg_b_a : p.rg_b_x)[c0 + l31];
        for (int i = tid; i < 5 * 256; i += NTHR) { const int j = i >> 8, c = i & 255; CW[i] = j < 4 ? p.rg_conv_w[j * 2048 + cb + c] : p.rg_conv_b[cb + c]; }
        if (tid < 32) { const float lam = p.rg_lambda[c0 + tid]; SPL[tid] = -8.0f * LOG2E * (fmaxf(-lam, 0.f) + log1pf(expf(-fabsf(lam)))); }
        u32x4 raw[11];
        rg_load_raw(PROJ, rowb, 0, tg, cb, cc, raw);
        float hstate = 0.f;
        __syncthreads();
        for (int tt = 0; tt < SEQ / 128; ++tt) {
            const int T0 = 128 * tt; const size_t R0 = rowb + T0;
            const u32x4 ryraw = *(const u32x4*)(PROJ + (R0 + et) * CD_IN + PJ_RY + c0 + ej);
            { float w0[8], w1[8], w2[8], w3[8], bb[8];
#pragma unroll
              for (int q = 0; q < 2; ++q) { const f32x4 a0 = *(const LAS f32x4*)(CW + 0 * 256 + 8 * cc + 4 * q), a1 = *(const LAS f32x4*)(CW + 1 * 256 + 8 * cc + 4 * q), a2 = *(const LAS f32x4*)(CW + 2 * 256 + 8 * cc + 4 * q),
                                                          a3 = *(const LAS f32x4*)(CW + 3 * 256 + 8 * cc + 4 * q), a4 = *(const LAS f32x4*)(CW + 4 * 256 + 8 * cc + 4 * q);
#pragma unroll
                  for (int e = 0; e < 4; ++e) { w0[4 * q + e] = a0[e]; w1[4 * q + e] = a1[e]; w2[4 * q + e] = a2[e]; w3[4 * q + e] = a3[e]; bb[4 * q + e] = a4[e]; } }
#pragma unroll
              for (int i = 0; i < 8; ++i) { float xo[8];
#pragma unroll
                  for (int e2 = 0; e2 < 4; ++e2) { const unsigned r0 = raw[i][e2], r1 = raw[i + 1][e2], r2 = raw[i + 2][e2], r3 = raw[i + 3][e2];
                      xo[2 * e2] = bb[2 * e2] + w0[2 * e2] * bflo(r0) + w1[2 * e2] * bflo(r1) + w2[2 * e2] * bflo(r2) + w3[2 * e2] * bflo(r3);
                      xo[2 * e2 + 1] = bb[2 * e2 + 1] + w0[2 * e2 + 1] * bfhi(r0) + w1[2 * e2 + 1] * bfhi(r1) + w2[2 * e2 + 1] * bfhi(r2) + w3[2 * e2 + 1] * bfhi(r3); }
                  u32x4 o; o.x = cvt_pk_bf16(xo[0], xo[1]); o.y = cvt_pk_bf16(xo[2], xo[3]); o.z = cvt_pk_bf16(xo[4], xo[5]); o.w = cvt_pk_bf16(xo[6], xo[7]);
                  *(LAS u32x4*)(lds + RG_XC + (8 * tg + i) * RG_XPITCH + 16 * cc) = o; } }
            if (tt + 1 < SEQ / 128) rg_load_raw(PROJ, rowb, T0 + 128, tg, cb, cc, raw);
            __syncthreads();
            { f32x16 acc; for (int i = 0; i < 16; ++i) acc[i] = 0.f;
              const LAS unsigned char* ap = lds + RG_XC + (32 * ti + l31) * RG_XPITCH + 16 * h;
#pragma unroll
              for (int s = 0; s < 16; ++s) { const bf16x8 a = *(const LAS bf16x8*)(ap + 32 * s); acc = MFMA32(a, wf[s], acc); }
              LAS float* gout = gate ? GA : GX;
#pragma unroll
              for (int r = 0; r < 16; ++r) { const float v = acc[r] + gbias; gout[(32 * ti + crow(r, h)) * 32 + l31] = __builtin_amdgcn_rcpf(1.0f + __expf(-v)); } }
            __syncthreads();
            { const u32x4 xr = *(const LAS u32x4*)(lds + RG_XC + et * RG_XPITCH + 2 * (32 * js + ej));
              const float xc[8] = {bflo(xr.x), bfhi(xr.x), bflo(xr.y), bfhi(xr.y), bflo(xr.z), bfhi(xr.z), bflo(xr.w), bfhi(xr.w)};
#pragma unroll
              for (int q = 0; q < 2; ++q) { f32x4 ga = *(const LAS f32x4*)(GA + et * 32 + ej + 4 * q), gx = *(const LAS f32x4*)(GX + et * 32 + ej + 4 * q); const f32x4 sp = *(const LAS f32x4*)(SPL + ej + 4 * q);
#pragma unroll
                  for (int e = 0; e < 4; ++e) { const float a = __builtin_amdgcn_exp2f(ga[e] * sp[e]); const float mult = sqrtf(fmaxf(1.0f - a * a, 0.f)); ga[e] = a; gx[e] = mult * gx[e] * xc[4 * q + e]; }
                  *(LAS f32x4*)(GA + et * 32 + ej + 4 * q) = ga; *(LAS f32x4*)(GX + et * 32 + ej + 4 * q) = gx; } }
            __syncthreads();
            if (wave == 0 && lane < 32) {
#pragma unroll 16
                for (int t = 0; t < 128; ++t) { hstate = GA[t * 32 + lane] * hstate + GX[t * 32 + lane]; HB[t * 32 + lane] = hstate; } }
            __syncthreads();
            { const float ry[8] = {bflo(ryraw.x), bfhi(ryraw.x), bflo(ryraw.y), bfhi(ryraw.y), bflo(ryraw.z), bfhi(ryraw.z), bflo(ryraw.w), bfhi(ryraw.w)};
              const f32x4 h0 = *(const LAS f32x4*)(HB + et * 32 + ej), h1 = *(const LAS f32x4*)(HB + et * 32 + ej + 4);
              u32x4 o; o.x = cvt_pk_bf16(h0.x * gelu_tanh(ry[0]), h0.y * gelu_tanh(ry[1])); o.y = cvt_pk_bf16(h0.z * gelu_tanh(ry[2]), h0.w * gelu_tanh(ry[3]));
              o.z = cvt_pk_bf16(h1.x * gelu_tanh(ry[4]), h1.y * gelu_tanh(ry[5])); o.w = cvt_pk_bf16(h1.z * gelu_tanh(ry[6]), h1.w * gelu_tanh(ry[7]));
              *(u32x4*)(O + (R0 + et) * DM + c0 + ej) = o; }
        }
        __syncthreads();
    }
}

#ifndef REP_P0
#define REP_P0 1
#endif
#ifndef REP_GEMM
#define REP_GEMM 1
#endif
#ifndef REP_MIX0
#define REP_MIX0 1
#endif
#ifndef REP_MIX1
#define REP_MIX1 1
#endif
#ifndef REP_RMS
#define REP_RMS 1
#endif
#ifndef MK_N_LAUNCHES
#define MK_N_LAUNCHES 1
#endif
constexpr int N_PHASES = 16;
struct Args { Params p; int li, pad; };

__device__ __forceinline__ void attn_phase_fox(const Params& p, LAS unsigned char* lds, int wave, int lane) {
    const bf16_t* PROJ = (const bf16_t*)(p.ws + WS_PROJ);
    const AttnIO io{PROJ + PJ_FQ, PROJ + PJ_FK, PROJ + PJ_FV, AB_MAIN, (bf16_t*)(p.ws + WS_O) + 2048, DM};
    const float* CF = (const float*)(p.ws + WS_CF);
    for (int pr = blockIdx.x; pr < 256; pr += gridDim.x) { const int b = pr >> 6, hd = (pr >> 2) & 15, x = pr & 3;
        fox_unit(io, CF, lds, b, hd, 7 - x, wave, lane);
        fox_unit(io, CF, lds, b, hd, x, wave, lane); }
}
__device__ __forceinline__ void attn_phase_sb(const Params& p, LAS unsigned char* lds, int wave, int lane) {
    const bf16_t* PROJ = (const bf16_t*)(p.ws + WS_PROJ);
    const AttnIO io{PROJ + PJ_SQ, PROJ + PJ_SK, PROJ + PJ_SV, CD_IN, (bf16_t*)(p.ws + WS_O) + 2048, DM};
    for (int pr = blockIdx.x; pr < 256; pr += gridDim.x) { const int b = pr >> 6, hd = (pr >> 2) & 15, x = pr & 3;
        sb_unit(io, lds, b, hd, 7 - x, wave, lane);
        sb_unit(io, lds, b, hd, x, wave, lane); }
}

template <int layer>
__device__ __forceinline__ void layer_phases(const Params& p, LAS unsigned char* lds, const XcdBarrier& bar, int lo, int hi, int G, int gw, int ngw, int wave, int lane) {
    unsigned char* ws = p.ws;
    bf16_t* U = (bf16_t*)(ws + WS_U); bf16_t* PROJ = (bf16_t*)(ws + WS_PROJ); bf16_t* O = (bf16_t*)(ws + WS_O); bf16_t* ACT = (bf16_t*)(ws + WS_ACT); pg8::ssq_t* SSQ = (pg8::ssq_t*)((unsigned*)(ws + WS_CTL) + CW_SSQ);
#define IN(k) (lo <= (k) && (k) < hi)
#define SEAM(k) do { if ((k) + 1 < hi) xcd_barrier(bar); } while (0)
        constexpr int kb = 1 + 7 * layer;
        if (IN(kb)) {
            if (layer == 0) {
                pg8::Gemm g{U, (const bf16_t*)(ws + WS_WAB_IN), MTOK, AB_MAIN, DM}; pg8::StaticOrder S; S.init(MTOK, AB_MAIN, G, (int)blockIdx.x);
                pg8::EpiBf16<false> E{PROJ, AB_MAIN, nullptr};
                for (int rep = 0; rep < REP_GEMM; ++rep) { pg8::gemm_phase<pg8::EpiBf16<false>, pg8::StaticOrder, true, true>(lds, g, S, E); __syncthreads(); }
                phase_small32(p, lds, wave, lane);
            } else {
                pg8::Gemm g{U, (const bf16_t*)(ws + WS_WCD_IN), MTOK, CD_IN, DM}; pg8::StaticOrder S; S.init(MTOK, CD_IN, G, (int)blockIdx.x);
                pg8::EpiBf16<true> E{PROJ, CD_IN, SSQ + 1 * MTOK};
                for (int rep = 0; rep < REP_GEMM; ++rep) { pg8::gemm_phase<pg8::EpiBf16<true>, pg8::StaticOrder, true, true>(lds, g, S, E); __syncthreads(); }
            }
            SEAM(kb);
        }
        if (layer == 0 && IN(kb + 1)) { for (int rep = 0; rep < (REP_MIX0 == 5 ? 2 : 1); ++rep) { phase_fox_cumsum(p, gw, ngw, lane); phase_gla_pre(p, lds, wave, lane); } SEAM(kb + 1); }
        if (IN(kb + 2)) {
            if (layer == 0) { phase_gla_seq(p, lds, wave, lane); __syncthreads(); attn_phase_fox(p, lds, wave, lane); __syncthreads();
#if REP_MIX0 == 3
 attn_phase_fox(p, lds, wave, lane); __syncthreads();
#endif
#if REP_MIX0 == 4
 phase_gla_seq(p, lds, wave, lane); __syncthreads();
#endif
 }
            else { phase_rg(p, lds, wave, lane); __syncthreads(); attn_phase_sb(p, lds, wave, lane); __syncthreads();
#if REP_MIX1 == 2
 phase_rg(p, lds, wave, lane); __syncthreads(); attn_phase_sb(p, lds, wave, lane); __syncthreads();
#endif
#if REP_MIX1 == 3
 phase_rg(p, lds, wave, lane); __syncthreads();
#endif
 }
            SEAM(kb + 2);
        }
        if (layer == 0 && IN(kb + 3)) { for (int rep = 0; rep < (REP_MIX0 == 6 ? 2 : 1); ++rep) phase_gla_post(p, gw, ngw, lane); SEAM(kb + 3); }
        if (IN(kb + 4)) {
            pg8::Gemm g{O, (const bf16_t*)(ws + (layer ? WS_WCD_OUT : WS_WAB_OUT)), MTOK, DM, DM}; pg8::StaticOrder S; S.init(MTOK, DM, G, (int)blockIdx.x);
            if (layer == 0) { pg8::EpiRes<true> E{p.x, U, DM, SSQ + (2 * layer) * MTOK}; pg8::gemm_phase<pg8::EpiRes<true>, pg8::StaticOrder, true, true>(lds, g, S, E); }
            else { pg8::EpiRes<false> E{U, U, DM, SSQ + (2 * layer) * MTOK}; pg8::gemm_phase<pg8::EpiRes<false>, pg8::StaticOrder, true, true>(lds, g, S, E); }
            SEAM(kb + 4);
        }
        if (IN(kb + 5)) {
            pg8::Gemm g{U, (const bf16_t*)(ws + (layer ? WS_WGU1 : WS_WGU0)), MTOK, 2 * DFF, DM}; pg8::StaticOrder S; S.init(MTOK, 2 * DFF, G, (int)blockIdx.x);
            pg8::EpiSwiGLU E{ACT, DFF, SSQ + (2 * layer) * MTOK};
            for (int rep = 0; rep < REP_GEMM; ++rep) { pg8::gemm_phase<pg8::EpiSwiGLU, pg8::StaticOrder, true, true>(lds, g, S, E); __syncthreads(); }
            SEAM(kb + 5);
        }
        if (IN(kb + 6)) {
            pg8::Gemm g{ACT, (const bf16_t*)(ws + (layer ? WS_WDN1 : WS_WDN0)), MTOK, DM, DFF}; pg8::StaticOrder S; S.init(MTOK, DM, G, (int)blockIdx.x);
            pg8::EpiRes<false> E{U, U, DM, SSQ + (2 * layer + 1) * MTOK};
            pg8::gemm_phase<pg8::EpiRes<false>, pg8::StaticOrder, true, true>(lds, g, S, E);
            SEAM(kb + 6);
        }
#undef IN
#undef SEAM
}

__global__ void __launch_bounds__(NTHR, 2) hybrid_fwd(Args args) {
    extern __shared__ __attribute__((aligned(16))) unsigned char lds_raw[];
    LAS unsigned char* lds = (LAS unsigned char*)lds_raw;
    const Params& p = args.p;
    const int tid = threadIdx.x, lane = tid & 63, wave = __builtin_amdgcn_readfirstlane(tid >> 6);
    const int G = gridDim.x, gw = blockIdx.x * NWAVES + wave, ngw = G * NWAVES;
    for (int u = tid; u < (LDS_BYTES - LDSCTL_OFF) / 4; u += NTHR) ((LAS unsigned*)(lds + LDSCTL_OFF))[u] = 0u;
    __syncthreads();
    unsigned* ctl = (unsigned*)(p.ws + WS_CTL);
    XcdBarrier bar = xcd_barrier_post(ctl + CW_BAR + args.li * XCD_BAR_WORDS, (volatile LAS unsigned*)(lds + MISC_OFF) + 8);
    const int lo = p.ph_lo, hi = p.ph_hi;
#define IN(k) (lo <= (k) && (k) < hi)
#define SEAM(k) do { if ((k) + 1 < hi) xcd_barrier(bar); } while (0)
    if (IN(0)) { for (int rep = 0; rep < REP_P0; ++rep) { phase_p0(p, lds, gw, ngw, wave, lane); __syncthreads(); } SEAM(0); }

    layer_phases<0>(p, lds, bar, lo, hi, G, gw, ngw, wave, lane);
    layer_phases<1>(p, lds, bar, lo, hi, G, gw, ngw, wave, lane);
    if (IN(15)) phase_final_norm((const bf16_t*)(p.ws + WS_U), (const unsigned long long*)((const unsigned*)(p.ws + WS_CTL) + CW_SSQ) + 3 * MTOK, p.final_norm, p.out, gw, ngw, lane);
#undef IN
#undef SEAM
}

extern "C" void kernel_launch(void* const* d_in, const int* in_sizes, int n_in, void* d_out, int out_size, void* d_ws, size_t ws_size, hipStream_t stream) {
    static int grid = 0;
    if (grid == 0) {
        if (n_in != 22 || in_sizes[0] != MTOK * DM || out_size != MTOK * DM || ws_size < WS_END) {
            fprintf(stderr, "kernel_launch: unexpected problem (n_in %d, in0 %d, out %d, ws %zu, need %zu); nothing launched\n", n_in, n_in > 0 ? in_sizes[0] : -1, out_size, ws_size, (size_t)WS_END); grid = -1; return; }
        int dev = 0, cus = 0, per_cu = 0;
        if (hipGetDevice(&dev) != hipSuccess || hipDeviceGetAttribute(&cus, hipDeviceAttributeMultiprocessorCount, dev) != hipSuccess) { fprintf(stderr, "kernel_launch: device query failed\n"); grid = -1; return; }
        if (hipFuncSetAttribute((const void*)hybrid_fwd, hipFuncAttributeMaxDynamicSharedMemorySize, LDS_BYTES) != hipSuccess) { fprintf(stderr, "kernel_launch: hipFuncSetAttribute failed\n"); grid = -1; return; }
        if (hipOccupancyMaxActiveBlocksPerMultiprocessor(&per_cu, (const void*)hybrid_fwd, NTHR, LDS_BYTES) != hipSuccess || per_cu < 1) {
            fprintf(stderr, "kernel_launch: occupancy query reports %d workgroups per CU; nothing launched\n", per_cu); (void)hipGetLastError(); grid = -1; return; }
        grid = cus;
    }
    if (grid < 0) return;
    if (hipMemsetAsync((char*)d_ws + WS_CTL, 0, CTL_ZERO_BYTES, stream) != hipSuccess) { fprintf(stderr, "kernel_launch: memset failed\n"); return; }
    Args a{};
    const float** pp = (const float**)&a.p;
    for (int i = 0; i < 22; ++i) pp[i] = (const float*)d_in[i];
    a.p.out = (float*)d_out; a.p.ws = (unsigned char*)d_ws;
#if MK_N_LAUNCHES == 1
    a.p.ph_lo = 0; a.p.ph_hi = N_PHASES; a.li = 0; a.pad = 0;
    hipLaunchKernelGGL(hybrid_fwd, dim3(grid), dim3(NTHR), LDS_BYTES, stream, a);
    { const hipError_t le = hipPeekAtLastError(); if (le != hipSuccess) fprintf(stderr, "kernel_launch: launch failed: %s\n", hipGetErrorName(le)); }
#else
    for (int k = 0; k < N_PHASES; ++k) { a.p.ph_lo = k; a.p.ph_hi = k + 1; a.li = k; a.pad = 0;
        hipLaunchKernelGGL(hybrid_fwd, dim3(grid), dim3(NTHR), LDS_BYTES, stream, a);
        const hipError_t le = hipPeekAtLastError(); if (le != hipSuccess) { fprintf(stderr, "kernel_launch: launch %d failed: %s\n", k, hipGetErrorName(le)); break; } }
#endif
}
```

Measured before the change: 6.199 ms.

## Pipeline weight conversion, defer layer-1 weights to GEMM tail, skip settled attention work

Several unrelated changes land together. Epilogues now hoist the rstd and residual loads ahead of use. Weight transposition is software-pipelined with register double-buffering, and part of the layer-1 down/out-projection conversion moves into the idle tail of the layer-0 SwiGLU GEMM. Forgetting attention applies the causal mask only on diagonal tiles and uses a lazy-rescale softmax. Stick-breaking attention switches from log space to a product form and exits early once the remaining stick is zero. It also adds a GLA chunk-prefetch helper and a REP_RES probe macro. The aim is to cut prologue conversion time and wasted attention work, at the cost of added complexity and some numerical risk from the product-form stick-breaking and the early exit.

```diff
diff --git a/kernel.hip b/kernel.hip
--- a/kernel.hip
+++ b/kernel.hip
@@ -78,13 +78,17 @@
     bf16_t* O; int ldc; const ssq_t* ssq;
     __device__ __forceinline__ void operator()(const f32x4 (&acc)[2][2][4][2], const Unit& u, int wr, int wc, int fr, int fq) const {
         const int row0 = u.pm * BM + wr * 64 + fr, col0 = u.pn * BM + wc * 32 + 8 * fq;
+        float rs[2][4];
 #pragma unroll
         for (int ai = 0; ai < 2; ++ai)
 #pragma unroll
+            for (int m = 0; m < 4; ++m) rs[ai][m] = SCALE ? ssq_rstd(ssq, row0 + ai * HALF + m * 16) : 1.0f;
+#pragma unroll
+        for (int ai = 0; ai < 2; ++ai)
+#pragma unroll
             for (int m = 0; m < 4; ++m) { const int row = row0 + ai * HALF + m * 16; bf16_t* rowp = O + (size_t)row * ldc + col0;
-                float rs = 1.0f; if (SCALE) rs = ssq_rstd(ssq, row);
-#pragma unroll
-                for (int bj = 0; bj < 2; ++bj) { const f32x4 v0 = acc[ai][bj][m][0] * rs, v1 = acc[ai][bj][m][1] * rs;
+#pragma unroll
+                for (int bj = 0; bj < 2; ++bj) { const f32x4 v0 = acc[ai][bj][m][0] * rs[ai][m], v1 = acc[ai][bj][m][1] * rs[ai][m];
                     u32x4 w; w.x = cvt_pk_bf16(v0[0], v0[1]); w.y = cvt_pk_bf16(v0[2], v0[3]); w.z = cvt_pk_bf16(v1[0], v1[1]); w.w = cvt_pk_bf16(v1[2], v1[3]);
                     *(u32x4*)(rowp + bj * HALF) = w; } }
     }
@@ -95,21 +99,26 @@
     __device__ __forceinline__ void operator()(const f32x4 (&acc)[2][2][4][2], const Unit& u, int wr, int wc, int fr, int fq) const {
         const int row0 = u.pm * BM + wr * 64 + fr, col0 = u.pn * BM + wc * 32 + 8 * fq;
 #pragma unroll
-        for (int ai = 0; ai < 2; ++ai)
+        for (int ai = 0; ai < 2; ++ai) {
+            f32x4 b0[4][2], b1[4][2];
+#pragma unroll
+            for (int m = 0; m < 4; ++m)
+#pragma unroll
+                for (int bj = 0; bj < 2; ++bj) { const size_t off = (size_t)(row0 + ai * HALF + m * 16) * ldc + col0 + bj * HALF;
+                    if (BASE_F32) { const float* bp = (const float*)base + off; b0[m][bj] = *(const f32x4*)bp; b1[m][bj] = *(const f32x4*)(bp + 4); }
+                    else { const u32x4 r = *(const u32x4*)((const bf16_t*)base + off);
+                        b0[m][bj] = (f32x4){__uint_as_float(r.x << 16), __uint_as_float(r.x & 0xffff0000u), __uint_as_float(r.y << 16), __uint_as_float(r.y & 0xffff0000u)};
+                        b1[m][bj] = (f32x4){__uint_as_float(r.z << 16), __uint_as_float(r.z & 0xffff0000u), __uint_as_float(r.w << 16), __uint_as_float(r.w & 0xffff0000u)}; } }
 #pragma unroll
             for (int m = 0; m < 4; ++m) { const int row = row0 + ai * HALF + m * 16; const size_t off = (size_t)row * ldc + col0; float q = 0.f;
 #pragma unroll
-                for (int bj = 0; bj < 2; ++bj) { f32x4 v0 = acc[ai][bj][m][0], v1 = acc[ai][bj][m][1];
-                    if (BASE_F32) { const float* bp = (const float*)base + off + bj * HALF; v0 += *(const f32x4*)bp; v1 += *(const f32x4*)(bp + 4); }
-                    else { const u32x4 r = *(const u32x4*)((const bf16_t*)base + off + bj * HALF);
-                        v0 += (f32x4){__uint_as_float(r.x << 16), __uint_as_float(r.x & 0xffff0000u), __uint_as_float(r.y << 16), __uint_as_float(r.y & 0xffff0000u)};
-                        v1 += (f32x4){__uint_as_float(r.z << 16), __uint_as_float(r.z & 0xffff0000u), __uint_as_float(r.w << 16), __uint_as_float(r.w & 0xffff0000u)}; }
+                for (int bj = 0; bj < 2; ++bj) { const f32x4 v0 = acc[ai][bj][m][0] + b0[m][bj], v1 = acc[ai][bj][m][1] + b1[m][bj];
                     q += ((v0[0] * v0[0] + v0[1] * v0[1]) + (v0[2] * v0[2] + v0[3] * v0[3])) + ((v1[0] * v1[0] + v1[1] * v1[1]) + (v1[2] * v1[2] + v1[3] * v1[3]));
                     u32x4 w; w.x = cvt_pk_bf16(v0[0], v0[1]); w.y = cvt_pk_bf16(v0[2], v0[3]); w.z = cvt_pk_bf16(v1[0], v1[1]); w.w = cvt_pk_bf16(v1[2], v1[3]);
                     *(u32x4*)(out + off + bj * HALF) = w; }
                 q += __shfl_xor(q, 16); q += __shfl_xor(q, 32);
-                if (fq == 0) atomicAdd(ssq + row, (ssq_t)(q * SSQ_FIX + 0.5f));
-                asm volatile("" ::: "memory"); }
+                if (fq == 0) atomicAdd(ssq + row, (ssq_t)(q * SSQ_FIX + 0.5f)); }
+        }
     }
 };
 struct EpiSwiGLU {
@@ -117,15 +126,19 @@
     bf16_t* O; int ldc; const ssq_t* ssq;
     __device__ __forceinline__ void operator()(const f32x4 (&acc)[2][2][4][2], const Unit& u, int wr, int wc, int fr, int fq) const {
         const int row0 = u.pm * BM + wr * 64 + fr, col0 = u.pn * HALF + wc * 32 + 8 * fq;
+        float rs[2][4];
 #pragma unroll
         for (int ai = 0; ai < 2; ++ai)
 #pragma unroll
+            for (int m = 0; m < 4; ++m) rs[ai][m] = ssq_rstd(ssq, row0 + ai * HALF + m * 16);
+#pragma unroll
+        for (int ai = 0; ai < 2; ++ai)
+#pragma unroll
             for (int m = 0; m < 4; ++m) { const int row = row0 + ai * HALF + m * 16; bf16_t* rowp = O + (size_t)row * ldc + col0; float a[8];
-                const float rs = ssq_rstd(ssq, row);
 #pragma unroll
                 for (int n = 0; n < 2; ++n)
 #pragma unroll
-                    for (int i = 0; i < 4; ++i) { const float g = acc[ai][0][m][n][i] * rs, up = acc[ai][1][m][n][i] * rs; a[4 * n + i] = g * up * __builtin_amdgcn_rcpf(1.0f + __expf(-g)); }
+                    for (int i = 0; i < 4; ++i) { const float g = acc[ai][0][m][n][i] * rs[ai][m], up = acc[ai][1][m][n][i] * rs[ai][m]; a[4 * n + i] = g * up * __builtin_amdgcn_rcpf(1.0f + __expf(-g)); }
                 u32x4 w; w.x = cvt_pk_bf16(a[0], a[1]); w.y = cvt_pk_bf16(a[2], a[3]); w.z = cvt_pk_bf16(a[4], a[5]); w.w = cvt_pk_bf16(a[6], a[7]);
                 *(u32x4*)rowp = w; }
     }
@@ -338,23 +351,31 @@
     float* out; unsigned char* ws; int ph_lo, ph_hi;
 };
 
-__device__ __forceinline__ void tr_item(const float* W, int ldn, int K, int n_src0, bf16_t* WT, int row_dst0, LAS float* scr, int kb, int lane, const float* gain = nullptr) {
-    const int k0 = 64 * kb, c = lane & 7;
+struct TrDesc { const float* src; bf16_t* dst; const float* gain; int ldn, K; };
+__device__ __forceinline__ void tr_load(const TrDesc& d, f32x4 (&v)[8], int lane) {
+    const float* sp = d.src + (size_t)(lane >> 3) * d.ldn + 4 * (lane & 7);
+#pragma unroll
+    for (int i = 0; i < 8; ++i) v[i] = *(const f32x4*)(sp + (size_t)(8 * i) * d.ldn);
+}
+__device__ __forceinline__ void tr_finish(const TrDesc& d, const f32x4 (&v)[8], LAS float* scr, int lane) {
+    const int c = lane & 7;
     f32x4 g0 = {1.f, 1.f, 1.f, 1.f}, g1 = {1.f, 1.f, 1.f, 1.f};
-    if (gain) { g0 = *(const f32x4*)(gain + k0 + 8 * c); g1 = *(const f32x4*)(gain + k0 + 8 * c + 4); }
-#pragma unroll 8
-    for (int i = 0; i < 32; ++i) { const int kk = 2 * i + (lane >> 5); scr[kk * 33 + (lane & 31)] = W[(size_t)(k0 + kk) * ldn + n_src0 + (lane & 31)]; }
+    if (d.gain) { g0 = *(const f32x4*)(d.gain + 8 * c); g1 = *(const f32x4*)(d.gain + 8 * c + 4); }
+#pragma unroll
+    for (int i = 0; i < 8; ++i) { LAS float* w = scr + (8 * i + (lane >> 3)) * 33 + 4 * c; w[0] = v[i].x; w[1] = v[i].y; w[2] = v[i].z; w[3] = v[i].w; }
     LDS_WAIT(); asm volatile("" ::: "memory");
 #pragma unroll
     for (int j = 0; j < 4; ++j) { const int n = (lane >> 3) + 8 * j; const LAS float* s = scr + (8 * c) * 33 + n;
         u32x4 o; o.x = cvt_pk_bf16(s[0 * 33] * g0.x, s[1 * 33] * g0.y); o.y = cvt_pk_bf16(s[2 * 33] * g0.z, s[3 * 33] * g0.w); o.z = cvt_pk_bf16(s[4 * 33] * g1.x, s[5 * 33] * g1.y); o.w = cvt_pk_bf16(s[6 * 33] * g1.z, s[7 * 33] * g1.w);
-        *(u32x4*)(WT + (size_t)(row_dst0 + n) * K + k0 + 8 * c) = o; }
+        *(u32x4*)(d.dst + (size_t)n * d.K + 8 * c) = o; }
     LDS_WAIT(); asm volatile("" ::: "memory");
 }
 #define TR_JOB(W_, ldn_, K_, nsrc0_, ncols_, WT_, rdst0_, gain_) { constexpr int nnb_ = (ncols_) / 32, nit_ = ((K_) / 64) * nnb_; \
-    if (r < nit_) { const int kb_ = r / nnb_, nb_ = r % nnb_; tr_item((W_), (ldn_), (K_), (nsrc0_) + 32 * nb_, (WT_), (rdst0_) + 32 * nb_, scr, kb_, lane, (gain_)); continue; } r -= nit_; }
+    if (r < nit_) { const int kb_ = r / nnb_, nb_ = r % nnb_; const float* g_ = (gain_); \
+        return TrDesc{(W_) + (size_t)(64 * kb_) * (ldn_) + (nsrc0_) + 32 * nb_, (WT_) + (size_t)((rdst0_) + 32 * nb_) * (K_) + 64 * kb_, g_ ? g_ + 64 * kb_ : nullptr, (ldn_), (K_)}; } r -= nit_; }
 #define TR_JOB_GU(W_, WT_, off_, gain_) { constexpr int nnb_ = DFF / 32, nit_ = (DM / 64) * nnb_; \
-    if (r < nit_) { const int kb_ = r / nnb_, nb_ = r % nnb_, c0_ = 32 * nb_; tr_item((W_), DFF, DM, c0_, (WT_), 256 * (c0_ / 128) + (c0_ % 128) + (off_), scr, kb_, lane, (gain_)); continue; } r -= nit_; }
+    if (r < nit_) { const int kb_ = r / nnb_, nb_ = r % nnb_, c0_ = 32 * nb_; \
+        return TrDesc{(W_) + (size_t)(64 * kb_) * DFF + c0_, (WT_) + (size_t)(256 * (c0_ / 128) + (c0_ % 128) + (off_)) * DM + 64 * kb_, (gain_) + 64 * kb_, DFF, DM}; } r -= nit_; }
 
 __device__ __forceinline__ void rms_row_bf16(const float* xrow, const float* g, bf16_t* orow, int lane) {
     const f32x4* xr = (const f32x4*)xrow + lane; const f32x4* gr = (const f32x4*)g + lane;
@@ -389,33 +410,58 @@
     for (int m = gw; m < MTOK; m += ngw) rms_row_bf16(src + (size_t)m * DM, g, dst + (size_t)m * DM, lane);
 }
 
+constexpr int P0_I_AB = (DM / 64) * (6144 / 32), P0_I_SQ = (DM / 64) * (DM / 32), P0_I_CD = (DM / 64) * (CD_IN / 32), P0_I_GU = (DM / 64) * (DFF / 32), P0_I_DN = (DFF / 64) * (DM / 32), P0_I_RG = 16 * (256 / 64) * (256 / 32);
+#ifndef TAILKB
+#define TAILKB 172
+#endif
+constexpr int P0_I_DN1 = (DFF / 64 - TAILKB) * (DM / 32), TAIL_ITEMS = TAILKB * (DM / 32);
+constexpr int P0_NITEMS = 2 * P0_I_AB + 1 * P0_I_SQ + P0_I_CD + 4 * P0_I_GU + 1 * P0_I_DN + P0_I_DN1 + P0_I_RG;
+__device__ __forceinline__ TrDesc p0_item(const Params& p, int it) {
+    unsigned char* ws = p.ws;
+    bf16_t* WAB_IN = (bf16_t*)(ws + WS_WAB_IN); bf16_t* WAB_OUT = (bf16_t*)(ws + WS_WAB_OUT); bf16_t* WGU0 = (bf16_t*)(ws + WS_WGU0); bf16_t* WDN0 = (bf16_t*)(ws + WS_WDN0);
+    bf16_t* WCD_IN = (bf16_t*)(ws + WS_WCD_IN); bf16_t* WGU1 = (bf16_t*)(ws + WS_WGU1);
+    bf16_t* WRG = (bf16_t*)(ws + WS_WRG);
+    int r = it;
+    TR_JOB(p.ab_w_in, AB_IN, DM, 0, 6144, WAB_IN, 0, (const float*)nullptr)
+    TR_JOB(p.ab_w_in, AB_IN, DM, 6160, 6144, WAB_IN, 6144, (const float*)nullptr)
+    TR_JOB(p.ab_w_out, DM, DM, 0, DM, WAB_OUT, 0, (const float*)nullptr)
+    TR_JOB_GU(p.ffn_w_gate, WGU0, 0, p.norm_ffn)
+    TR_JOB_GU(p.ffn_w_up, WGU0, 128, p.norm_ffn)
+    TR_JOB(p.ffn_w_down, DM, DFF, 0, DM, WDN0, 0, (const float*)nullptr)
+    TR_JOB(p.cd_w_in, CD_IN, DM, 0, CD_IN, WCD_IN, 0, p.norm_mix + DM)
+    TR_JOB_GU(p.ffn_w_gate + (size_t)DM * DFF, WGU1, 0, p.norm_ffn + DM)
+    TR_JOB_GU(p.ffn_w_up + (size_t)DM * DFF, WGU1, 128, p.norm_ffn + DM)
+    { constexpr int nnb_ = DM / 32; if (r < P0_I_DN1) { const int kb_ = TAILKB + r / nnb_, nb_ = r % nnb_;
+        return TrDesc{p.ffn_w_down + (size_t)DFF * DM + (size_t)(64 * kb_) * DM + 32 * nb_, (bf16_t*)(ws + WS_WDN1) + (size_t)(32 * nb_) * DFF + 64 * kb_, nullptr, DM, DFF}; } r -= P0_I_DN1; }
+    const int mat = r / 32, rr = r % 32, kb_ = rr / 8, nb_ = rr % 8;
+    const float* W = (mat < 8 ? p.rg_w_x : p.rg_w_a) + (size_t)(mat & 7) * 65536;
+    return TrDesc{W + (size_t)(64 * kb_) * 256 + 32 * nb_, WRG + (size_t)mat * 65536 + (size_t)(32 * nb_) * 256 + 64 * kb_, nullptr, 256, 256};
+}
+template <class F> __device__ __forceinline__ void tr_run(F item, int first, int step, int n, LAS float* scr, int lane) {
+    if (first >= n) return;
+    TrDesc cur = item(first); f32x4 va[8], vb[8];
+    tr_load(cur, va, lane);
+    for (int it = first; it < n; it += 2 * step) {
+        const bool h1 = it + step < n, h2 = it + 2 * step < n;
+        TrDesc nx = cur; if (h1) { nx = item(it + step); tr_load(nx, vb, lane); }
+        tr_finish(cur, va, scr, lane);
+        if (h2) { cur = item(it + 2 * step); tr_load(cur, va, lane); }
+        if (h1) tr_finish(nx, vb, scr, lane);
+    }
+}
+struct TailItem { const float* W; bf16_t* WT; const float* W2; bf16_t* WT2;
+    __device__ __forceinline__ TrDesc operator()(int r) const { constexpr int nnb = DM / 32;
+        if (r < TAIL_ITEMS) { const int kb = r / nnb, nb = r % nnb; return TrDesc{W + (size_t)(64 * kb) * DM + 32 * nb, WT + (size_t)(32 * nb) * DFF + 64 * kb, nullptr, DM, DFF}; }
+        r -= TAIL_ITEMS; const int kb = r / nnb, nb = r % nnb; return TrDesc{W2 + (size_t)(64 * kb) * DM + 32 * nb, WT2 + (size_t)(32 * nb) * DM + 64 * kb, nullptr, DM, DM}; } };
+struct P0Item { const Params* p; __device__ __forceinline__ TrDesc operator()(int r) const { return p0_item(*p, r); } };
+__device__ __forceinline__ void tail_convert(const Params& p, LAS unsigned char* lds, int tw, int ntw, int wave, int lane) {
+    TailItem ti{p.ffn_w_down + (size_t)DFF * DM, (bf16_t*)(p.ws + WS_WDN1), p.cd_w_out, (bf16_t*)(p.ws + WS_WCD_OUT)};
+    tr_run(ti, tw, ntw, TAIL_ITEMS + P0_I_SQ, (LAS float*)(lds + wave * 8704), lane);
+}
 __device__ __forceinline__ void phase_p0(const Params& p, LAS unsigned char* lds, int gw, int ngw, int wave, int lane) {
     unsigned char* ws = p.ws;
     LAS float* scr = (LAS float*)(lds + wave * 8704);
-    bf16_t* WAB_IN = (bf16_t*)(ws + WS_WAB_IN); bf16_t* WAB_OUT = (bf16_t*)(ws + WS_WAB_OUT); bf16_t* WGU0 = (bf16_t*)(ws + WS_WGU0); bf16_t* WDN0 = (bf16_t*)(ws + WS_WDN0);
-    bf16_t* WCD_IN = (bf16_t*)(ws + WS_WCD_IN); bf16_t* WCD_OUT = (bf16_t*)(ws + WS_WCD_OUT); bf16_t* WGU1 = (bf16_t*)(ws + WS_WGU1); bf16_t* WDN1 = (bf16_t*)(ws + WS_WDN1);
-    bf16_t* WRG = (bf16_t*)(ws + WS_WRG);
-    constexpr int I_AB = (DM / 64) * (6144 / 32), I_SQ = (DM / 64) * (DM / 32), I_CD = (DM / 64) * (CD_IN / 32), I_GU = (DM / 64) * (DFF / 32), I_DN = (DFF / 64) * (DM / 32), I_RG = 16 * (256 / 64) * (256 / 32);
-    constexpr int NITEMS = 2 * I_AB + 2 * I_SQ + I_CD + 4 * I_GU + 2 * I_DN + I_RG;
-    for (int it = gw; it < NITEMS; it += ngw) {
-        int r = it;
-        TR_JOB(p.ab_w_in, AB_IN, DM, 0, 6144, WAB_IN, 0, nullptr)
-        TR_JOB(p.ab_w_in, AB_IN, DM, 6160, 6144, WAB_IN, 6144, nullptr)
-        TR_JOB(p.ab_w_out, DM, DM, 0, DM, WAB_OUT, 0, nullptr)
-        TR_JOB_GU(p.ffn_w_gate, WGU0, 0, p.norm_ffn)
-        TR_JOB_GU(p.ffn_w_up, WGU0, 128, p.norm_ffn)
-        TR_JOB(p.ffn_w_down, DM, DFF, 0, DM, WDN0, 0, nullptr)
-        TR_JOB(p.cd_w_in, CD_IN, DM, 0, CD_IN, WCD_IN, 0, p.norm_mix + DM)
-        TR_JOB(p.cd_w_out, DM, DM, 0, DM, WCD_OUT, 0, nullptr)
-        TR_JOB_GU(p.ffn_w_gate + (size_t)DM * DFF, WGU1, 0, p.norm_ffn + DM)
-        TR_JOB_GU(p.ffn_w_up + (size_t)DM * DFF, WGU1, 128, p.norm_ffn + DM)
-        TR_JOB(p.ffn_w_down + (size_t)DFF * DM, DM, DFF, 0, DM, WDN1, 0, nullptr)
-        {
-            const int mat = r / 32, rr = r % 32, kb_ = rr / 8, nb_ = rr % 8;
-            const float* W = (mat < 8 ? p.rg_w_x : p.rg_w_a) + (size_t)(mat & 7) * 65536;
-            tr_item(W, 256, 256, 32 * nb_, WRG + (size_t)mat * 65536, 32 * nb_, scr, kb_, lane);
-        }
-    }
+    { P0Item pi{&p}; tr_run(pi, gw, ngw, P0_NITEMS, scr, lane); }
     { bf16_t* WS_ = (bf16_t*)(ws + WS_WSMALL);
       for (int i = gw * 64 + lane; i < 32 * DM; i += ngw * 64) { const int c = i & 31, k = i >> 5; const int sc = c < 16 ? 6144 + c : 12304 + (c - 16);
           WS_[(size_t)c * DM + k] = f2bf(p.ab_w_in[(size_t)k * AB_IN + sc]); } }
@@ -515,6 +561,18 @@
 }
 
 constexpr int VT_PITCH = 144;
+struct GlaChunk { u32x2 vraw; bf16x8 qa00, qa01, qa10, qa11, kd0, kd1, kd2, kd3, pa; f32x4 gd0, gd1, gd2, gd3; };
+__device__ __forceinline__ void gla_load_chunk(GlaChunk& r, const bf16_t* PROJ, const bf16_t* QT, const bf16_t* KDT, const bf16_t* PM, const float* GDEC, int b, int hd, int v0, int c, int wave, int tid, int h, int l31) {
+    const int R0 = b * SEQ + 64 * c, cu = (b * 4 + hd) * 32 + c;
+    { const int s = tid >> 3, v4 = (tid & 7) * 4; r.vraw = *(const u32x2*)(PROJ + (size_t)(R0 + s) * AB_MAIN + PJ_GV + hd * 512 + v0 + v4); }
+    { const bf16_t* q0 = QT + (size_t)(R0 + l31) * 1024 + hd * 256 + 32 * wave + 4 * h; const bf16_t* q1 = q0 + (size_t)32 * 1024;
+      r.qa00 = cat4(*(const s16x4*)q0, *(const s16x4*)(q0 + 8)); r.qa01 = cat4(*(const s16x4*)(q0 + 16), *(const s16x4*)(q0 + 24));
+      r.qa10 = cat4(*(const s16x4*)q1, *(const s16x4*)(q1 + 8)); r.qa11 = cat4(*(const s16x4*)(q1 + 16), *(const s16x4*)(q1 + 24)); }
+    { const bf16_t* kp = KDT + ((size_t)cu * 256 + 32 * wave + l31) * 64 + 8 * h;
+      r.kd0 = *(const bf16x8*)kp; r.kd1 = *(const bf16x8*)(kp + 16); r.kd2 = *(const bf16x8*)(kp + 32); r.kd3 = *(const bf16x8*)(kp + 48); }
+    r.pa = *(const bf16x8*)(PM + (size_t)cu * 4096 + (32 * (wave & 1) + l31) * 64 + 16 * (wave >> 1) + 8 * h);
+    { const float* gp = GDEC + (size_t)cu * 256 + 32 * wave + 4 * h; r.gd0 = *(const f32x4*)gp; r.gd1 = *(const f32x4*)(gp + 8); r.gd2 = *(const f32x4*)(gp + 16); r.gd3 = *(const f32x4*)(gp + 24); }
+}
 __device__ __forceinline__ void phase_gla_seq(const Params& p, LAS unsigned char* lds, int wave, int lane) {
     const unsigned char* ws = p.ws;
     const bf16_t* PROJ = (const bf16_t*)(ws + WS_PROJ); const bf16_t* QT = (const bf16_t*)(ws + WS_QT); const bf16_t* KDT = (const bf16_t*)(ws + WS_KDT); const bf16_t* PM = (const bf16_t*)(ws + WS_PM);
@@ -525,42 +583,32 @@
     for (int unit = blockIdx.x; unit < NB * 4 * 16; unit += gridDim.x) {
         const int b = unit >> 6, hd = (unit >> 4) & 3, vs = unit & 15, v0 = 32 * vs;
         f32x16 S; for (int i = 0; i < 16; ++i) S[i] = 0.f;
+        GlaChunk cur, nxt;
+        gla_load_chunk(cur, PROJ, QT, KDT, PM, GDEC, b, hd, v0, 0, wave, tid, h, l31);
+        nxt = cur;
         for (int c = 0; c < 32; ++c) {
-            const int R0 = b * SEQ + 64 * c, cu = (b * 4 + hd) * 32 + c;
+            const int R0 = b * SEQ + 64 * c;
             LAS unsigned char* vt = VT + (c & 1) * (32 * VT_PITCH);
-            { const int s = tid >> 3, v4 = (tid & 7) * 4; const u32x2 raw = *(const u32x2*)(PROJ + (size_t)(R0 + s) * AB_MAIN + PJ_GV + hd * 512 + v0 + v4);
+            { const int s = tid >> 3, v4 = (tid & 7) * 4; const u32x2 raw = cur.vraw;
               *(LAS bf16_t*)(vt + (v4 + 0) * VT_PITCH + 2 * s) = (bf16_t)(raw.x & 0xffffu); *(LAS bf16_t*)(vt + (v4 + 1) * VT_PITCH + 2 * s) = (bf16_t)(raw.x >> 16);
               *(LAS bf16_t*)(vt + (v4 + 2) * VT_PITCH + 2 * s) = (bf16_t)(raw.y & 0xffffu); *(LAS bf16_t*)(vt + (v4 + 3) * VT_PITCH + 2 * s) = (bf16_t)(raw.y >> 16); }
-            bf16x8 qa[2][2];
-#pragma unroll
-            for (int ti = 0; ti < 2; ++ti)
-#pragma unroll
-                for (int s2 = 0; s2 < 2; ++s2) { const bf16_t* q = QT + (size_t)(R0 + 32 * ti + l31) * 1024 + hd * 256 + 32 * wave + 16 * s2 + 4 * h;
-                    const s16x4 lo = *(const s16x4*)q, hi = *(const s16x4*)(q + 8); qa[ti][s2] = cat4(lo, hi); }
-            bf16x8 kda[4];
-#pragma unroll
-            for (int ss = 0; ss < 4; ++ss) kda[ss] = *(const bf16x8*)(KDT + ((size_t)cu * 256 + 32 * wave + l31) * 64 + 16 * ss + 8 * h);
+            if (c + 1 < 32) gla_load_chunk(nxt, PROJ, QT, KDT, PM, GDEC, b, hd, v0, c + 1, wave, tid, h, l31);
+            __syncthreads();
             const int tip = wave & 1, ssp = wave >> 1;
-            const bf16x8 pa = *(const bf16x8*)(PM + (size_t)cu * 4096 + (32 * tip + l31) * 64 + 16 * ssp + 8 * h);
-            f32x4 gd[4];
-#pragma unroll
-            for (int g = 0; g < 4; ++g) gd[g] = *(const f32x4*)(GDEC + (size_t)cu * 256 + 32 * wave + 8 * g + 4 * h);
-            __syncthreads();
             f32x16 oacc[2];
 #pragma unroll
             for (int ti = 0; ti < 2; ++ti) for (int i = 0; i < 16; ++i) oacc[ti][i] = 0.f;
             const bf16x8 sb0 = pack8(S[0], S[1], S[2], S[3], S[4], S[5], S[6], S[7]), sb1 = pack8(S[8], S[9], S[10], S[11], S[12], S[13], S[14], S[15]);
-#pragma unroll
-            for (int ti = 0; ti < 2; ++ti) { oacc[ti] = MFMA32(qa[ti][0], sb0, oacc[ti]); oacc[ti] = MFMA32(qa[ti][1], sb1, oacc[ti]); }
+            oacc[0] = MFMA32(cur.qa00, sb0, oacc[0]); oacc[0] = MFMA32(cur.qa01, sb1, oacc[0]);
+            oacc[1] = MFMA32(cur.qa10, sb0, oacc[1]); oacc[1] = MFMA32(cur.qa11, sb1, oacc[1]);
             bf16x8 vb[4];
 #pragma unroll
             for (int ss = 0; ss < 4; ++ss) vb[ss] = *(const LAS bf16x8*)(vt + l31 * VT_PITCH + 32 * ss + 16 * h);
             { const bf16x8 vbp = ssp == 0 ? vb[0] : ssp == 1 ? vb[1] : ssp == 2 ? vb[2] : vb[3];
-              if (tip == 0) oacc[0] = MFMA32(pa, vbp, oacc[0]); else oacc[1] = MFMA32(pa, vbp, oacc[1]); }
-#pragma unroll
-            for (int r = 0; r < 16; ++r) S[r] *= gd[r >> 2][r & 3];
-#pragma unroll
-            for (int ss = 0; ss < 4; ++ss) S = MFMA32(kda[ss], vb[ss], S);
+              if (tip == 0) oacc[0] = MFMA32(cur.pa, vbp, oacc[0]); else oacc[1] = MFMA32(cur.pa, vbp, oacc[1]); }
+#pragma unroll
+            for (int i = 0; i < 4; ++i) { S[i] *= cur.gd0[i]; S[4 + i] *= cur.gd1[i]; S[8 + i] *= cur.gd2[i]; S[12 + i] *= cur.gd3[i]; }
+            S = MFMA32(cur.kd0, vb[0], S); S = MFMA32(cur.kd1, vb[1], S); S = MFMA32(cur.kd2, vb[2], S); S = MFMA32(cur.kd3, vb[3], S);
 #pragma unroll
             for (int ti = 0; ti < 2; ++ti)
 #pragma unroll
@@ -573,6 +621,7 @@
               float q = (o.x * o.x + o.y * o.y) + (o.z * o.z + o.w * o.w);
               q += __shfl_xor(q, 1); q += __shfl_xor(q, 2); q += __shfl_xor(q, 4);
               if ((tid & 7) == 0) SSQ[(size_t)(R0 + t) * 64 + hd * 16 + vs] = q; }
+            cur = nxt;
         }
         __syncthreads();
     }
@@ -598,7 +647,7 @@
 
 constexpr int AK_PITCH = 272, AV_PITCH = 320;
 constexpr int AK_BYTES = 64 * AK_PITCH, AV_BYTES = 64 * AV_PITCH;
-constexpr int A_KOFF = 0, A_VOFF = 2 * AK_BYTES, A_COFF = A_VOFF + 2 * AV_BYTES;
+constexpr int A_KOFF = 0, A_VOFF = 2 * AK_BYTES, A_COFF = A_VOFF + 2 * AV_BYTES, A_FLAGS = A_COFF + 512;
 constexpr float ATT_SCALE = 0.08838834764831845f;
 constexpr float LOG2E = 1.4426950408889634f;
 
@@ -645,7 +694,7 @@
 
 __device__ __forceinline__ void fox_unit(const AttnIO& io, const float* CF, LAS unsigned char* lds, int b, int hd, int qb, int wave, int lane) {
     const int tid = threadIdx.x, h = lane >> 5, l31 = lane & 31;
-    const size_t rowbase = (size_t)b * SEQ; const int qpos = 256 * qb + 32 * wave + l31;
+    const size_t rowbase = (size_t)b * SEQ; const int q0w = 256 * qb + 32 * wave, qpos = q0w + l31;
     const float* cf = CF + (size_t)(b * 16 + hd) * SEQ;
     bf16x8 qf[8];
 #pragma unroll
@@ -658,33 +707,36 @@
     const int ntiles = 4 * qb + 4;
     u32x4 kr[2], vr[2];
     LAS float* cks = (LAS float*)(lds + A_COFF);
-    attn_stage_load(io, rowbase, hd, 0, kr, vr, tid);
+    attn_stage_load(io, rowbase, hd, 64 * (ntiles - 1), kr, vr, tid);
     attn_stage_store(lds, 0, kr, vr, tid);
-    if (tid < 64) cks[tid] = cf[tid] * LOG2E;
+    if (tid < 64) cks[tid] = cf[64 * (ntiles - 1) + tid] * LOG2E;
     __syncthreads();
-    for (int j = 0; j < ntiles; ++j) {
-        const int buf = j & 1; const bool more = j + 1 < ntiles;
+    for (int jj = 0; jj < ntiles; ++jj) {
+        const int j = ntiles - 1 - jj, buf = jj & 1; const bool more = jj + 1 < ntiles;
         float cnext = 0.f;
-        if (more) { attn_stage_load(io, rowbase, hd, 64 * (j + 1), kr, vr, tid); if (tid < 64) cnext = cf[64 * (j + 1) + tid] * LOG2E; }
-        if (64 * j <= 256 * qb + 32 * wave + 31) {
+        if (more) { attn_stage_load(io, rowbase, hd, 64 * (j - 1), kr, vr, tid); if (tid < 64) cnext = cf[64 * (j - 1) + tid] * LOG2E; }
+        if (64 * j <= q0w + 31) {
             f32x16 s0, s1; attn_qk(lds, buf, qf, s0, s1, lane);
             const LAS float* ck = cks + buf * 64;
+            const bool diag = 64 * j + 63 > q0w;
             float mx = -__builtin_inff();
 #pragma unroll
             for (int g = 0; g < 4; ++g) { const f32x4 c0 = *(const LAS f32x4*)(ck + 8 * g + 4 * h), c1 = *(const LAS f32x4*)(ck + 32 + 8 * g + 4 * h);
 #pragma unroll
                 for (int i = 0; i < 4; ++i) { const int r = 4 * g + i, key = 64 * j + 8 * g + 4 * h + i;
                     float y0 = s0[r] * (ATT_SCALE * LOG2E) + (cq - c0[i]), y1 = s1[r] * (ATT_SCALE * LOG2E) + (cq - c1[i]);
-                    y0 = key <= qpos ? y0 : -__builtin_inff(); y1 = key + 32 <= qpos ? y1 : -__builtin_inff();
+                    if (diag) { y0 = key <= qpos ? y0 : -__builtin_inff(); y1 = key + 32 <= qpos ? y1 : -__builtin_inff(); }
                     s0[r] = y0; s1[r] = y1; mx = fmaxf(mx, fmaxf(y0, y1)); } }
             mx = fmaxf(mx, __shfl_xor(mx, 32));
-            const float mn = fmaxf(m, mx), alpha = __builtin_amdgcn_exp2f(m - mn); m = mn;
+            if (!__all(mx - m <= 8.0f)) {
+                const float mn = fmaxf(m, mx), alpha = __builtin_amdgcn_exp2f(m - mn); m = mn; l *= alpha;
+#pragma unroll
+                for (int dt = 0; dt < 4; ++dt) for (int i = 0; i < 16; ++i) o[dt][i] *= alpha;
+            }
             float ps = 0.f;
 #pragma unroll
-            for (int r = 0; r < 16; ++r) { s0[r] = __builtin_amdgcn_exp2f(s0[r] - mn); s1[r] = __builtin_amdgcn_exp2f(s1[r] - mn); ps += s0[r] + s1[r]; }
-            l = l * alpha + ps;
-#pragma unroll
-            for (int dt = 0; dt < 4; ++dt) for (int i = 0; i < 16; ++i) o[dt][i] *= alpha;
+            for (int r = 0; r < 16; ++r) { s0[r] = __builtin_amdgcn_exp2f(s0[r] - m); s1[r] = __builtin_amdgcn_exp2f(s1[r] - m); ps += s0[r] + s1[r]; }
+            l += ps;
             attn_pv(lds, buf, s0, s1, o, lane);
         }
         if (more) { attn_stage_store(lds, buf ^ 1, kr, vr, tid); if (tid < 64) cks[(buf ^ 1) * 64 + tid] = cnext; }
@@ -694,27 +746,24 @@
     attn_store_o(io, rowbase + qpos, hd, o, 1.0f / l, lane);
 }
 
-__device__ __forceinline__ void sb_subtile(f32x16& s, int keybase, int qpos, int h, float& R) {
-    float lb[16], l1[16];
-#pragma unroll
-    for (int r = 0; r < 16; ++r) { const float z = s[r] * ATT_SCALE; const int key = keybase + crow(r, h);
-        const float lp = __logf(1.0f + __expf(-fabsf(z)));
-        lb[r] = fminf(z, 0.f) - lp; l1[r] = key < qpos ? lb[r] - z : 0.f; }
+__device__ __forceinline__ void sb_subtile(f32x16& s, int keybase, int qpos, int h, float& P, bool diag) {
+    float be[16], om[16];
+#pragma unroll
+    for (int r = 0; r < 16; ++r) { const float z2 = s[r] * (ATT_SCALE * LOG2E); const float t = __builtin_amdgcn_exp2f(-fabsf(z2)); const float rr = __builtin_amdgcn_rcpf(1.0f + t), tr = t * rr;
+        const bool pos = z2 >= 0.f; be[r] = pos ? rr : tr; om[r] = pos ? tr : rr;
+        if (diag) { const bool valid = keybase + crow(r, h) < qpos; be[r] = valid ? be[r] : 0.f; om[r] = valid ? om[r] : 1.0f; } }
     float T[4], Tp[4];
 #pragma unroll
-    for (int g = 0; g < 4; ++g) { T[g] = (l1[4 * g] + l1[4 * g + 1]) + (l1[4 * g + 2] + l1[4 * g + 3]); Tp[g] = __shfl_xor(T[g], 32); }
-    float run = R;
+    for (int g = 0; g < 4; ++g) { T[g] = (om[4 * g] * om[4 * g + 1]) * (om[4 * g + 2] * om[4 * g + 3]); Tp[g] = __shfl_xor(T[g], 32); }
+    float run = P;
 #pragma unroll
     for (int g = 3; g >= 0; --g) {
-        const float off = h ? run : run + Tp[g];
-        const float sf2 = l1[4 * g + 3], sf1 = sf2 + l1[4 * g + 2], sf0 = sf1 + l1[4 * g + 1];
-        const float e3 = lb[4 * g + 3] + off, e2 = lb[4 * g + 2] + off + sf2, e1 = lb[4 * g + 1] + off + sf1, e0 = lb[4 * g] + off + sf0;
-        const int key = keybase + 8 * g + 4 * h;
-        s[4 * g + 3] = key + 3 < qpos ? __builtin_amdgcn_exp2f(e3 * LOG2E) : 0.f; s[4 * g + 2] = key + 2 < qpos ? __builtin_amdgcn_exp2f(e2 * LOG2E) : 0.f;
-        s[4 * g + 1] = key + 1 < qpos ? __builtin_amdgcn_exp2f(e1 * LOG2E) : 0.f; s[4 * g] = key < qpos ? __builtin_amdgcn_exp2f(e0 * LOG2E) : 0.f;
-        run += T[g] + Tp[g];
-    }
-    R = run;
+        const float off = h ? run : run * Tp[g];
+        const float sf2 = om[4 * g + 3], sf1 = sf2 * om[4 * g + 2], sf0 = sf1 * om[4 * g + 1];
+        s[4 * g + 3] = be[4 * g + 3] * off; s[4 * g + 2] = be[4 * g + 2] * (off * sf2); s[4 * g + 1] = be[4 * g + 1] * (off * sf1); s[4 * g] = be[4 * g] * (off * sf0);
+        run *= T[g] * Tp[g];
+    }
+    P = run;
 }
 __device__ __forceinline__ void sb_unit(const AttnIO& io, LAS unsigned char* lds, int b, int hd, int qb, int wave, int lane) {
     const int tid = threadIdx.x, h = lane >> 5, l31 = lane & 31;
@@ -725,23 +774,30 @@
     f32x16 o[4];
 #pragma unroll
     for (int dt = 0; dt < 4; ++dt) for (int i = 0; i < 16; ++i) o[dt][i] = 0.f;
-    float R = 0.f;
+    float R = 1.0f;
+    bool wdone = false;
     const int ntiles = 4 * qb + 4;
     u32x4 kr[2], vr[2];
+    LAS unsigned* flags = (LAS unsigned*)(lds + A_FLAGS);
     attn_stage_load(io, rowbase, hd, 64 * (ntiles - 1), kr, vr, tid);
     attn_stage_store(lds, 0, kr, vr, tid);
     __syncthreads();
     for (int jj = 0; jj < ntiles; ++jj) {
         const int j = ntiles - 1 - jj, buf = jj & 1; const bool more = jj + 1 < ntiles;
         if (more) attn_stage_load(io, rowbase, hd, 64 * (j - 1), kr, vr, tid);
-        if (64 * j < 256 * qb + 32 * wave + 31) {
+        if (!wdone && 64 * j < 256 * qb + 32 * wave + 31) {
             f32x16 s0, s1; attn_qk(lds, buf, qf, s0, s1, lane);
-            sb_subtile(s1, 64 * j + 32, qpos, h, R);
-            sb_subtile(s0, 64 * j, qpos, h, R);
+            const bool diag = 64 * j + 63 >= 256 * qb + 32 * wave;
+            sb_subtile(s1, 64 * j + 32, qpos, h, R, diag);
+            sb_subtile(s0, 64 * j, qpos, h, R, diag);
             attn_pv(lds, buf, s0, s1, o, lane);
+            wdone = __all(R == 0.0f);
         }
         if (more) attn_stage_store(lds, buf ^ 1, kr, vr, tid);
+        if (lane == 0) flags[buf * 8 + wave] = wdone ? 1u : 0u;
         __syncthreads();
+        { const u32x4 f0 = *(const LAS u32x4*)(flags + buf * 8), f1 = *(const LAS u32x4*)(flags + buf * 8 + 4);
+          if ((f0.x & f0.y & f0.z & f0.w & f1.x & f1.y & f1.z & f1.w) != 0u) break; }
     }
     attn_store_o(io, rowbase + qpos, hd, o, 1.0f, lane);
 }
@@ -836,6 +892,9 @@
 #endif
 #ifndef REP_MIX1
 #define REP_MIX1 1
+#endif
+#ifndef REP_RES
+#define REP_RES 1
 #endif
 #ifndef REP_RMS
 #define REP_RMS 1
@@ -905,6 +964,9 @@
         if (layer == 0 && IN(kb + 3)) { for (int rep = 0; rep < (REP_MIX0 == 6 ? 2 : 1); ++rep) phase_gla_post(p, gw, ngw, lane); SEAM(kb + 3); }
         if (IN(kb + 4)) {
             pg8::Gemm g{O, (const bf16_t*)(ws + (layer ? WS_WCD_OUT : WS_WAB_OUT)), MTOK, DM, DM}; pg8::StaticOrder S; S.init(MTOK, DM, G, (int)blockIdx.x);
+#if REP_RES == 2
+            { pg8::EpiRes<false> E{U, (bf16_t*)(ws + WS_ORAW), DM, (pg8::ssq_t*)(ws + WS_SSQ)}; pg8::gemm_phase<pg8::EpiRes<false>, pg8::StaticOrder, true, true>(lds, g, S, E); __syncthreads(); }
+#endif
             if (layer == 0) { pg8::EpiRes<true> E{p.x, U, DM, SSQ + (2 * layer) * MTOK}; pg8::gemm_phase<pg8::EpiRes<true>, pg8::StaticOrder, true, true>(lds, g, S, E); }
             else { pg8::EpiRes<false> E{U, U, DM, SSQ + (2 * layer) * MTOK}; pg8::gemm_phase<pg8::EpiRes<false>, pg8::StaticOrder, true, true>(lds, g, S, E); }
             SEAM(kb + 4);
@@ -913,10 +975,15 @@
             pg8::Gemm g{U, (const bf16_t*)(ws + (layer ? WS_WGU1 : WS_WGU0)), MTOK, 2 * DFF, DM}; pg8::StaticOrder S; S.init(MTOK, 2 * DFF, G, (int)blockIdx.x);
             pg8::EpiSwiGLU E{ACT, DFF, SSQ + (2 * layer) * MTOK};
             for (int rep = 0; rep < REP_GEMM; ++rep) { pg8::gemm_phase<pg8::EpiSwiGLU, pg8::StaticOrder, true, true>(lds, g, S, E); __syncthreads(); }
+            if (layer == 0) { const int rem = (MTOK / 256) * (2 * DFF / 256) % G, c = (int)blockIdx.x;
+                if (rem == 0) tail_convert(p, lds, c * NWAVES + wave, G * NWAVES, wave, lane); else if (c >= rem) tail_convert(p, lds, (c - rem) * NWAVES + wave, (G - rem) * NWAVES, wave, lane); }
             SEAM(kb + 5);
         }
         if (IN(kb + 6)) {
             pg8::Gemm g{ACT, (const bf16_t*)(ws + (layer ? WS_WDN1 : WS_WDN0)), MTOK, DM, DFF}; pg8::StaticOrder S; S.init(MTOK, DM, G, (int)blockIdx.x);
+#if REP_RES == 2
+            { pg8::EpiRes<false> E{U, (bf16_t*)(ws + WS_ORAW), DM, (pg8::ssq_t*)(ws + WS_SSQ)}; pg8::gemm_phase<pg8::EpiRes<false>, pg8::StaticOrder, true, true>(lds, g, S, E); __syncthreads(); }
+#endif
             pg8::EpiRes<false> E{U, U, DM, SSQ + (2 * layer + 1) * MTOK};
             pg8::gemm_phase<pg8::EpiRes<false>, pg8::StaticOrder, true, true>(lds, g, S, E);
             SEAM(kb + 6);
```

After: 6.014 ms. -3.0%, faster.
